# Optimization experiments

Measured on AMD Instinct MI355X. Metric: run time of the kernel, lower is better.

Reference implementation:

```python
"""Bidirectional hybrid encoder trunk: DEPTH pre-norm residual layers, each a single
mixer sub-layer with two parallel token-mixer branches (bidirectional chunkwise mLSTM
and bidirectional RG-LRU), each widened with a SiLU gate path, projected to D_MODEL,
merged by per-channel sigmoid gates computed from the normalised input, followed by one
output projection. A final RMSNorm is applied.

Inputs:  x (BATCH, SEQ, D_MODEL) float32 plus per-layer parameters (leading DEPTH axis).
Output:  (BATCH, SEQ, D_MODEL).
"""
import jax, jax.numpy as jnp
from jax import lax
import numpy as np

D_MODEL = 2048
BATCH = 4
SEQ = 4096
DEPTH = 2

MLSTM_HEADS = 4
MLSTM_QK_DIM = 256
MLSTM_V_DIM = 512
MLSTM_QK_WIDTH = MLSTM_HEADS * MLSTM_QK_DIM
MLSTM_WIDTH = MLSTM_HEADS * MLSTM_V_DIM
CHUNK = 64
N_GATE_COLS = 4 * MLSTM_HEADS
LRU_WIDTH = D_MODEL
LRU_BLOCKS = 16
LRU_BLOCK_DIM = LRU_WIDTH // LRU_BLOCKS
LRU_C = 8.0
CONV_W = 4
CONV_LEFT = 2
N_DIR = 2
NORM_EPS = 1e-6
N_IN = 2 * MLSTM_QK_WIDTH + 3 * MLSTM_WIDTH + N_GATE_COLS + 2 * LRU_WIDTH + 2 * D_MODEL


def _rms_norm(x, g):
    xf = x.astype(jnp.float32)
    y = xf * lax.rsqrt(jnp.mean(xf * xf, axis=-1, keepdims=True) + NORM_EPS)
    return (y * g.astype(jnp.float32)).astype(x.dtype)


def _to_heads(t, head_dim):
    b, s, _ = t.shape
    return t.reshape(b, s, -1, head_dim).transpose(0, 2, 1, 3).astype(jnp.float32)


def _mlstm_one_direction(q, k, v, i_pre, f_pre):
    """Stabilised chunkwise-parallel mLSTM scan in the forward order of the given arrays.
    q, k: (B, H, S, DQK); v: (B, H, S, DV); i_pre, f_pre: (B, H, S). Returns (B, H, S, DV).
    Recurrence: C_t = f_t C_{t-1} + i_t v_t k_t^T, n_t = f_t n_{t-1} + i_t k_t,
    h_t = (C_t q_t) / max(|n_t . q_t|, 1), i_t = exp(i_pre), f_t = sigmoid(f_pre),
    carried with running-max stabiliser m."""
    bsz, nh, s, _ = q.shape
    nc = s // CHUNK

    def chunks(t):
        return jnp.moveaxis(t.reshape((bsz, nh, nc, CHUNK) + t.shape[3:]), 2, 0)

    b_cum = jnp.cumsum(chunks(jax.nn.log_sigmoid(f_pre)), axis=-1)
    lower = jnp.tril(jnp.ones((CHUNK, CHUNK), dtype=bool))

    def step(carry, xs):
        c_st, n_st, m_st = carry
        qc, kc, vc, ic, bc = xs
        d_log = jnp.where(lower, bc[..., :, None] - bc[..., None, :] + ic[..., None, :], -jnp.inf)
        inter_log = bc + m_st[..., None]
        m_row = jnp.maximum(inter_log, jnp.max(d_log, axis=-1))
        w_intra = jnp.exp(d_log - m_row[..., None])
        w_inter = jnp.exp(inter_log - m_row)
        scores = jnp.einsum('bhjk,bhsk->bhjs', qc, kc) * w_intra
        num = (jnp.einsum('bhjs,bhsv->bhjv', scores, vc)
               + w_inter[..., None] * jnp.einsum('bhjk,bhvk->bhjv', qc, c_st))
        den = jnp.sum(scores, axis=-1) + w_inter * jnp.einsum('bhjk,bhk->bhj', qc, n_st)
        h = num / jnp.maximum(jnp.abs(den), jnp.exp(-m_row))[..., None]
        g_tot = bc[..., -1]
        w_log = g_tot[..., None] - bc + ic
        m_new = jnp.maximum(g_tot + m_st, jnp.max(w_log, axis=-1))
        w_k = jnp.exp(w_log - m_new[..., None])
        decay = jnp.exp(g_tot + m_st - m_new)
        c_new = decay[..., None, None] * c_st + jnp.einsum('bhsv,bhsk->bhvk', vc * w_k[..., None], kc)
        n_new = decay[..., None] * n_st + jnp.einsum('bhs,bhsk->bhk', w_k, kc)
        return (c_new, n_new, m_new), h

    init = (jnp.zeros((bsz, nh, MLSTM_V_DIM, MLSTM_QK_DIM), jnp.float32),
            jnp.zeros((bsz, nh, MLSTM_QK_DIM), jnp.float32),
            jnp.zeros((bsz, nh), jnp.float32))
    _, h = lax.scan(step, init, (chunks(q), chunks(k), chunks(v), chunks(i_pre), b_cum))
    return jnp.moveaxis(h, 0, 2).reshape(bsz, nh, s, MLSTM_V_DIM)


def _mlstm_branch(q_p, k_p, v_p, o_p, z_p, gif_p, b_if, head_g):
    bsz, s, _ = v_p.shape
    q = _to_heads(q_p, MLSTM_QK_DIM)
    k = _to_heads(k_p, MLSTM_QK_DIM) * (MLSTM_QK_DIM ** -0.5)
    v = _to_heads(v_p, MLSTM_V_DIM)
    gates = (gif_p.astype(jnp.float32) + b_if.astype(jnp.float32)).transpose(0, 2, 1)
    i_f, i_b, f_f, f_b = jnp.split(gates, 4, axis=1)
    flip = lambda t: jnp.flip(t, axis=2)
    h_fwd = _mlstm_one_direction(q, k, v, i_f, f_f)
    h_bwd = flip(_mlstm_one_direction(flip(q), flip(k), flip(v), flip(i_b), flip(f_b)))
    h = h_fwd + h_bwd
    h = h * lax.rsqrt(jnp.mean(h * h, axis=-1, keepdims=True) + NORM_EPS)
    h = h.transpose(0, 2, 1, 3).reshape(bsz, s, MLSTM_WIDTH) * head_g.astype(jnp.float32)
    h = h * jax.nn.sigmoid(o_p.astype(jnp.float32)) * jax.nn.silu(z_p.astype(jnp.float32))
    return h.astype(v_p.dtype)


def _rglru_one_direction(xc, w_r, b_r, w_i, b_i, lam, reverse):
    bsz, s, w = xc.shape
    xb = xc.reshape(bsz, s, LRU_BLOCKS, LRU_BLOCK_DIM)
    r = jax.nn.sigmoid(jnp.einsum('bsnc,ncd->bsnd', xb, w_r.astype(jnp.float32)).reshape(bsz, s, w)
                       + b_r.astype(jnp.float32))
    i = jax.nn.sigmoid(jnp.einsum('bsnc,ncd->bsnd', xb, w_i.astype(jnp.float32)).reshape(bsz, s, w)
                       + b_i.astype(jnp.float32))
    log_a = -LRU_C * r * jax.nn.softplus(-lam.astype(jnp.float32))
    a = jnp.exp(log_a)
    u = jnp.sqrt(-jnp.expm1(2.0 * log_a)) * (i * xc)

    def combine(left, right):
        a1, b1 = left
        a2, b2 = right
        return a1 * a2, a2 * b1 + b2

    _, h = lax.associative_scan(combine, (a, u), reverse=reverse, axis=1)
    return h


def _rglru_branch(x_p, z_p, conv_w, conv_b, w_rg, b_rg, lam):
    s = x_p.shape[1]
    xf = x_p.astype(jnp.float32)
    xpad = jnp.pad(xf, ((0, 0), (CONV_LEFT, CONV_W - 1 - CONV_LEFT), (0, 0)))
    cw = conv_w.astype(jnp.float32)
    xc = conv_b.astype(jnp.float32) + sum(xpad[:, t:t + s] * cw[t] for t in range(CONV_W))
    h = (_rglru_one_direction(xc, w_rg[0, 0], b_rg[0, 0], w_rg[0, 1], b_rg[0, 1], lam[0], False)
         + _rglru_one_direction(xc, w_rg[1, 0], b_rg[1, 0], w_rg[1, 1], b_rg[1, 1], lam[1], True))
    return (h * jax.nn.silu(z_p.astype(jnp.float32))).astype(x_p.dtype)


def _hybrid_layer(x, norm_g, w_in, b_if, head_g, conv_w, conv_b, w_rg, b_rg, lam,
                  w_branch_a, w_branch_b, w_out):
    h = _rms_norm(x, norm_g)
    proj = jnp.einsum('bsd,dn->bsn', h, w_in.astype(h.dtype))
    sizes = [MLSTM_QK_WIDTH, MLSTM_QK_WIDTH, MLSTM_WIDTH, MLSTM_WIDTH, MLSTM_WIDTH,
             N_GATE_COLS, LRU_WIDTH, LRU_WIDTH, D_MODEL]
    cuts = [int(c) for c in np.cumsum(sizes)]
    q_p, k_p, v_p, o_p, za_p, gif_p, xb_p, zb_p, ga_p, gb_p = jnp.split(proj, cuts, axis=-1)
    ya = _mlstm_branch(q_p, k_p, v_p, o_p, za_p, gif_p, b_if, head_g)
    yb = _rglru_branch(xb_p, zb_p, conv_w, conv_b, w_rg, b_rg, lam)
    ya = jnp.einsum('bsw,wd->bsd', ya, w_branch_a.astype(ya.dtype))
    yb = jnp.einsum('bsw,wd->bsd', yb, w_branch_b.astype(yb.dtype))
    merged = (jax.nn.sigmoid(ga_p.astype(jnp.float32)) * ya.astype(jnp.float32)
              + jax.nn.sigmoid(gb_p.astype(jnp.float32)) * yb.astype(jnp.float32)).astype(x.dtype)
    return x + jnp.einsum('bsd,de->bse', merged, w_out.astype(x.dtype))


def setup_inputs(seed: int = 0) -> dict:
    key = jax.random.key(seed)
    ks = jax.random.split(key, 16)
    f32 = jnp.float32
    nrm = lambda k, shape, scale: jax.random.normal(k, shape, f32) * scale
    x = jax.random.normal(ks[0], (BATCH, SEQ, D_MODEL), f32)
    norm_g = 1.0 + nrm(ks[1], (DEPTH, D_MODEL), 0.02)
    w_in = nrm(ks[2], (DEPTH, D_MODEL, N_IN), D_MODEL ** -0.5)
    i_bias = nrm(ks[3], (DEPTH, 2 * MLSTM_HEADS), 0.1)
    f_bias = 3.0 + 3.0 * jax.random.uniform(ks[4], (DEPTH, 2 * MLSTM_HEADS), f32)
    b_if = jnp.concatenate([i_bias, f_bias], axis=-1)
    head_g = 1.0 + nrm(ks[5], (DEPTH, MLSTM_WIDTH), 0.02)
    conv_w = nrm(ks[6], (DEPTH, CONV_W, LRU_WIDTH), CONV_W ** -0.5)
    conv_b = nrm(ks[7], (DEPTH, LRU_WIDTH), 0.02)
    w_rg = nrm(ks[8], (DEPTH, N_DIR, 2, LRU_BLOCKS, LRU_BLOCK_DIM, LRU_BLOCK_DIM), LRU_BLOCK_DIM ** -0.5)
    b_rg = nrm(ks[9], (DEPTH, N_DIR, 2, LRU_WIDTH), 0.02)
    u = jax.random.uniform(ks[10], (DEPTH, N_DIR, LRU_WIDTH), f32, 0.9, 0.999)
    lru_lambda = jnp.log(u) - jnp.log1p(-u)
    w_branch_a = nrm(ks[11], (DEPTH, MLSTM_WIDTH, D_MODEL), MLSTM_WIDTH ** -0.5)
    w_branch_b = nrm(ks[12], (DEPTH, LRU_WIDTH, D_MODEL), LRU_WIDTH ** -0.5)
    w_out = nrm(ks[13], (DEPTH, D_MODEL, D_MODEL), D_MODEL ** -0.5)
    final_g = 1.0 + nrm(ks[14], (D_MODEL,), 0.02)
    return {"x": x, "norm_g": norm_g, "w_in": w_in, "b_if": b_if, "head_g": head_g,
            "conv_w": conv_w, "conv_b": conv_b, "w_rg": w_rg, "b_rg": b_rg,
            "lru_lambda": lru_lambda, "w_branch_a": w_branch_a, "w_branch_b": w_branch_b,
            "w_out": w_out, "final_g": final_g}


def reference(x, norm_g, w_in, b_if, head_g, conv_w, conv_b, w_rg, b_rg, lru_lambda,
              w_branch_a, w_branch_b, w_out, final_g):
    h = x
    for layer in range(DEPTH):
        h = _hybrid_layer(h, norm_g[layer], w_in[layer], b_if[layer], head_g[layer],
                          conv_w[layer], conv_b[layer], w_rg[layer], b_rg[layer],
                          lru_lambda[layer], w_branch_a[layer], w_branch_b[layer], w_out[layer])
    return _rms_norm(h, final_g)
```

## Files before the change

kernel.hip:

```cpp
#include <hip/hip_runtime.h>
#include <hip/hip_cooperative_groups.h>
#include <cstdio>
#include <cstdint>
namespace cg = cooperative_groups;

#ifndef PROBE_DUP
#define PROBE_DUP 0
#endif
#ifndef COOP
#define COOP 1
#endif

typedef unsigned short u16;
using bf16x8 = __attribute__((ext_vector_type(8))) short;
using u16x4 = __attribute__((ext_vector_type(4))) unsigned short;
using f32x4 = __attribute__((ext_vector_type(4))) float;
using f32x16 = __attribute__((ext_vector_type(16))) float;

constexpr int T = 16384, SEQ = 4096, DM = 2048, NIN = 16400;
constexpr float EPS = 1e-6f;
constexpr size_t MiB = 1ull << 20;
constexpr size_t WS_WT0 = 0;
constexpr size_t WS_WT1 = 64 * MiB;
constexpr size_t WS_WSM = 128 * MiB;
constexpr size_t WSM_STRIDE = 27 * MiB;
constexpr size_t WS_Q = 182 * MiB, WS_K = 214 * MiB, WS_KT = 246 * MiB, WS_VT = 278 * MiB, WS_O = 342 * MiB,
                 WS_ZA = 406 * MiB, WS_XBP = 470 * MiB, WS_ZB = 534 * MiB, WS_GA = 598 * MiB, WS_GB = 662 * MiB,
                 WS_XB16 = 726 * MiB,
                 WS_LHF = 790 * MiB, WS_LHB = 854 * MiB, WS_RS = 918 * MiB, WS_GATES = 918 * MiB + 65536,
                 WS_END = 920 * MiB;
constexpr int LDS_BYTES = 160 * 1024;

struct Params {
  const float *x, *norm_g, *w_in, *b_if, *head_g, *conv_w, *conv_b, *w_rg, *b_rg, *lam, *w_a, *w_b, *w_o, *final_g;
  float* out;
  unsigned char* ws;
};

__device__ __forceinline__ u16 f2bf(float f) {
  uint32_t u = __float_as_uint(f);
  u += 0x7fffu + ((u >> 16) & 1u);
  return (u16)(u >> 16);
}
typedef unsigned u32x4 __attribute__((ext_vector_type(4)));
__device__ __forceinline__ unsigned cvt_pk_bf16(float lo, float hi) {
  unsigned r;
  asm volatile("v_cvt_pk_bf16_f32 %0, %1, %2" : "=v"(r) : "v"(lo), "v"(hi));
  return r;
}
__device__ __forceinline__ float bf2f(u16 h) { return __uint_as_float(((uint32_t)h) << 16); }
__device__ __forceinline__ int fresh_lane() {
  int l;
  asm volatile("v_mbcnt_lo_u32_b32 %0, -1, 0\n\tv_mbcnt_hi_u32_b32 %0, -1, %0" : "=v"(l));
  return l & 63;
}
#define TID_DECL const int tid = wave * 64 + fresh_lane()
__device__ __forceinline__ float sigmoidf_(float x) { return 1.f / (1.f + __expf(-x)); }

__device__ __forceinline__ void tconv_tile(const float* __restrict__ src, long ld_src, int k0, int n0s, u16* __restrict__ dst,
                           long ld_dst, int n0d, const float* __restrict__ rowscale, float cs, float* tile, int wave) {
  TID_DECL;
  {
    const int c4 = tid & 31, r = tid >> 5;
#pragma unroll
    for (int i = 0; i < 8; ++i) {
      int kl = r + 16 * i;
      float4 v = *(const float4*)(src + (long)(k0 + kl) * ld_src + n0s + c4 * 4);
      float sc = cs * (rowscale ? rowscale[k0 + kl] : 1.f);
      float* t = tile + kl * 129 + c4 * 4;
      t[0] = v.x * sc; t[1] = v.y * sc; t[2] = v.z * sc; t[3] = v.w * sc;
    }
  }
  __syncthreads();
#pragma unroll
  for (int i = 0; i < 4; ++i) {
    const int id = tid + 512 * i, nl = id >> 4, kc = id & 15;
    const float* t = tile + (kc * 8) * 129 + nl;
    u32x4 wv;
    wv.x = cvt_pk_bf16(t[0], t[129]);
    wv.y = cvt_pk_bf16(t[2 * 129], t[3 * 129]);
    wv.z = cvt_pk_bf16(t[4 * 129], t[5 * 129]);
    wv.w = cvt_pk_bf16(t[6 * 129], t[7 * 129]);
    *(u32x4*)(dst + (long)(n0d + nl) * ld_dst + k0 + kc * 8) = wv;
  }
  __syncthreads();
}

__device__ __forceinline__ void phase_convert(const Params& p, char* lds, int wave) {
  TID_DECL;
  float* tile = (float*)lds;
  constexpr int PER_LAYER = 2048 + 768 + 64 + 1;
  for (int it = blockIdx.x; it < 2 * PER_LAYER; it += gridDim.x) {
    int l = it / PER_LAYER, r = it % PER_LAYER;
    unsigned char* wsm = p.ws + WS_WSM + (size_t)l * WSM_STRIDE;
    if (r < 2048) {
      int kt = r & 15, nt = r >> 4;
      int n0d = nt * 128, n0s = n0d < 8192 ? n0d : n0d + 16;
      float cs = (n0d >= 1024 && n0d < 2048) ? 0.0625f : 1.f;
      u16* dst = (u16*)(p.ws + (l ? WS_WT1 : WS_WT0));
      tconv_tile(p.w_in + (size_t)l * DM * NIN, NIN, kt * 128, n0s, dst, DM, n0d, p.norm_g + l * DM, cs, tile, wave);
    } else if (r < 2048 + 768) {
      int q = r - 2048, which = q >> 8, tt = q & 255, kt = tt & 15, nt = tt >> 4;
      const float* src = (which == 0 ? p.w_a : which == 1 ? p.w_b : p.w_o) + (size_t)l * DM * DM;
      u16* dst = (u16*)(wsm + (size_t)which * 8 * MiB);
      tconv_tile(src, DM, kt * 128, nt * 128, dst, DM, nt * 128, nullptr, 1.f, tile, wave);
    } else if (r < 2048 + 768 + 64) {
      int mat = r - 2048 - 768;
      const float* src = p.w_rg + ((size_t)l * 64 + mat) * 16384;
      u16* dst = (u16*)(wsm + 24 * MiB) + (size_t)mat * 16384;
      tconv_tile(src, 128, 0, 0, dst, 128, 0, nullptr, 1.f, tile, wave);
    } else {
      u16* dst = (u16*)(wsm + 26 * MiB);
      const float* src = p.w_in + (size_t)l * DM * NIN;
      for (int i = tid; i < 16 * DM; i += 512) {
        int j = i >> 11, k = i & 2047;
        dst[i] = f2bf(src[(size_t)k * NIN + 8192 + j] * p.norm_g[l * DM + k]);
      }
    }
  }
}

__device__ __forceinline__ void phase_rowpass(const Params& p, int layer, const float* __restrict__ xin, int wave) {
  int lane = fresh_lane(), wid = wave;
  int gw = blockIdx.x * 8 + wid, nw = gridDim.x * 8;
  int r = lane & 15, q = lane >> 4;
  u16* xb16 = (u16*)(p.ws + WS_XB16);
  float* rs = (float*)(p.ws + WS_RS);
  float* gates = (float*)(p.ws + WS_GATES);
  const u16* wg = (const u16*)(p.ws + WS_WSM + (size_t)layer * WSM_STRIDE + 26 * MiB);
  for (int rt = gw; rt < T / 16; rt += nw) {
    int row = rt * 16 + r;
    const float* xr = xin + (size_t)row * DM + q * 8;
    f32x4 acc = {0.f, 0.f, 0.f, 0.f};
    float ss = 0.f;
#pragma unroll 4
    for (int kk = 0; kk < 64; ++kk) {
      float4 a0 = *(const float4*)(xr + kk * 32);
      float4 a1 = *(const float4*)(xr + kk * 32 + 4);
      ss += a0.x * a0.x + a0.y * a0.y + a0.z * a0.z + a0.w * a0.w + a1.x * a1.x + a1.y * a1.y + a1.z * a1.z + a1.w * a1.w;
      bf16x8 af;
      af[0] = (short)f2bf(a0.x); af[1] = (short)f2bf(a0.y); af[2] = (short)f2bf(a0.z); af[3] = (short)f2bf(a0.w);
      af[4] = (short)f2bf(a1.x); af[5] = (short)f2bf(a1.y); af[6] = (short)f2bf(a1.z); af[7] = (short)f2bf(a1.w);
      *(bf16x8*)(xb16 + (size_t)row * DM + kk * 32 + q * 8) = af;
      bf16x8 bfr = *(const bf16x8*)(wg + (size_t)r * DM + kk * 32 + q * 8);
      acc = __builtin_amdgcn_mfma_f32_16x16x32_bf16(af, bfr, acc, 0, 0, 0);
    }
    ss += __shfl_xor(ss, 16);
    ss += __shfl_xor(ss, 32);
    float rsv = rsqrtf(ss * (1.f / DM) + EPS);
    if (q == 0) rs[row] = rsv;
    float bias = p.b_if[layer * 16 + r];
#pragma unroll
    for (int j = 0; j < 4; ++j) {
      float rr = __shfl(rsv, q * 4 + j);
      gates[(size_t)(rt * 16 + q * 4 + j) * 16 + r] = acc[j] * rr + bias;
    }
  }
}

__device__ __forceinline__ void phase_final(const Params& p, int wave) {
  int lane = fresh_lane(), wid = wave;
  int gw = blockIdx.x * 8 + wid, nw = gridDim.x * 8;
  for (int row = gw; row < T; row += nw) {
    float* xr = p.out + (size_t)row * DM;
    float4 v[8];
    float ss = 0.f;
#pragma unroll
    for (int i = 0; i < 8; ++i) {
      v[i] = *(const float4*)(xr + i * 256 + lane * 4);
      ss += v[i].x * v[i].x + v[i].y * v[i].y + v[i].z * v[i].z + v[i].w * v[i].w;
    }
#pragma unroll
    for (int o = 32; o >= 1; o >>= 1) ss += __shfl_xor(ss, o);
    float rsv = rsqrtf(ss * (1.f / DM) + EPS);
#pragma unroll
    for (int i = 0; i < 8; ++i) {
      float4 g = *(const float4*)(p.final_g + i * 256 + lane * 4);
      float4 o4;
      o4.x = v[i].x * rsv * g.x; o4.y = v[i].y * rsv * g.y; o4.z = v[i].z * rsv * g.z; o4.w = v[i].w * rsv * g.w;
      *(float4*)(xr + i * 256 + lane * 4) = o4;
    }
  }
}

#define LAS __attribute__((address_space(3)))
constexpr int BM = 256, BK = 64, HALF = 128, HTB = HALF * BK * 2, GK = 2048;
typedef f32x4 acc_t[2][2][4][2];
__device__ __forceinline__ int lds_byte(int r, int c) {
  const int st = (r >> 4) * 2 + (c >> 5), rr = r & 15, cc = c & 31, ob = rr * 64 + cc * 2;
  return st * 1024 + (ob ^ (((ob >> 9) & 1) << 5));
}
__device__ __forceinline__ void stage_rc(int b, int& R, int& C) {
  const int st = b / 1024, sb = b % 1024, swz = sb ^ (((sb >> 9) & 1) << 5);
  R = (st >> 1) * 16 + swz / 64;
  C = (st & 1) * 32 + (swz % 64) / 2;
}
__device__ __forceinline__ int perm32(int rho) { const int n = rho >> 4, i = rho & 15; return 8 * (i >> 2) + 4 * n + (i & 3); }
struct Unit { int pm, pn, aux; const char* A; const char* B; };

__device__ __forceinline__ void tile_map(int wgid, int nM, int nN, int& pm, int& pn) {
  int nwg = nM * nN;
  int q = nwg / 8, r = nwg % 8, xcd = wgid % 8, off = wgid / 8;
  wgid = (xcd < r ? xcd * (q + 1) : r * (q + 1) + (xcd - r) * q) + off;
  int nig = 8 * nN, gid = wgid / nig, fm = gid * 8, gsz = min(nM - fm, 8);
  pm = fm + ((wgid % nig) % gsz);
  pn = (wgid % nig) / gsz;
}

template <class Epi, class Sched>
__device__ __forceinline__ void gemm_stream(char* lds_, const Sched& S, const Epi& E, int wave) {
  LAS unsigned char* lds = (LAS unsigned char*)lds_;
  const int lane = fresh_lane(), tid = wave * 64 + lane, wid = wave, wr = wid >> 2, wc = wid & 3, fr = lane & 15, fq = lane >> 4;
  constexpr int K = GK, nt = K / BK;
  unsigned voffA[2], voffB[2];
#pragma unroll
  for (int i = 0; i < 2; ++i) {
    int R, C;
    stage_rc(tid * 16 + i * 8192, R, C);
    const int Rb = Epi::PERM ? ((R & ~31) + perm32(R & 31)) : R;
    voffA[i] = (unsigned)(R * K + C) * 2u;
    voffB[i] = (unsigned)(Rb * K + C) * 2u;
  }
  constexpr size_t kstep = (size_t)(BK * 2), hstep = (size_t)HALF * K * 2;
  const unsigned ldsw = (unsigned)wid * 1024u;
  const int aoff = lds_byte(wr * 64 + fr, fq * 8), boff = lds_byte(wc * 32 + fr, fq * 8);
#define G_SA(b, h) (((b) * 2 + (h)) * HTB)
#define G_SB(b, h) ((4 + (b) * 2 + (h)) * HTB)
#define G_STAGE(bufoff, gbase, voff)                                                                               \
  do {                                                                                                             \
    _Pragma("unroll") for (int _i = 0; _i < 2; ++_i) __builtin_amdgcn_global_load_lds(                             \
        (const unsigned*)((const char*)(gbase) + (voff)[_i]), (LAS unsigned*)(lds + (bufoff) + ldsw + _i * 8192), 16, 0, 0); \
  } while (0)
#define G_LDA(dst, b, h)                                                                                           \
  do {                                                                                                             \
    _Pragma("unroll") for (int m = 0; m < 4; ++m) _Pragma("unroll") for (int k = 0; k < 2; ++k) dst[m][k] =        \
        *(const LAS bf16x8*)(lds + G_SA(b, h) + aoff + m * 2048 + k * 1024);                                       \
  } while (0)
#define G_LDB(dst, b, h)                                                                                           \
  do {                                                                                                             \
    _Pragma("unroll") for (int n = 0; n < 2; ++n) _Pragma("unroll") for (int k = 0; k < 2; ++k) dst[n][k] =        \
        *(const LAS bf16x8*)(lds + G_SB(b, h) + boff + n * 2048 + k * 1024);                                       \
  } while (0)
#define G_MMA(ai, bj, At_, Bt_)                                                                                    \
  do {                                                                                                             \
    __builtin_amdgcn_s_setprio(1);                                                                                 \
    _Pragma("unroll") for (int m = 0; m < 4; ++m) _Pragma("unroll") for (int n = 0; n < 2; ++n)                    \
        _Pragma("unroll") for (int k = 0; k < 2; ++k) acc[ai][bj][m][n] =                                          \
            __builtin_amdgcn_mfma_f32_16x16x32_bf16(Bt_[n][k], At_[m][k], acc[ai][bj][m][n], 0, 0, 0);            \
    __builtin_amdgcn_s_setprio(0);                                                                                 \
  } while (0)
#define G_WAIT_V(n) asm volatile("s_waitcnt vmcnt(" #n ")" ::: "memory")
#define G_WAIT_L(n) asm volatile("s_waitcnt lgkmcnt(" #n ")" ::: "memory")
#define G_BAR __builtin_amdgcn_s_barrier()
#define G_SCHED __builtin_amdgcn_sched_barrier(0)
#define G_ZERO_ACC()                                                                                               \
  do {                                                                                                             \
    _Pragma("unroll") for (int a = 0; a < 2; ++a) _Pragma("unroll") for (int b = 0; b < 2; ++b)                    \
        _Pragma("unroll") for (int m = 0; m < 4; ++m) _Pragma("unroll") for (int n = 0; n < 2; ++n)                \
            acc[a][b][m][n] = (f32x4){0.f, 0.f, 0.f, 0.f};                                                         \
  } while (0)
  Unit cur, nxt;
  int ui = 0;
  if (!S.next(0, cur)) return;
  acc_t acc;
  G_ZERO_ACC();
  bf16x8 At[4][2], B0[2][2], B1[2][2];
  const char* cA = cur.A;
  const char* cB = cur.B;
  G_STAGE(G_SB(0, 0), cB, voffB); G_STAGE(G_SA(0, 0), cA, voffA); G_STAGE(G_SB(0, 1), cB + hstep, voffB); G_STAGE(G_SA(0, 1), cA + hstep, voffA);
  if (wr == 1) G_BAR;
  G_WAIT_V(4); G_BAR;
  G_STAGE(G_SB(1, 0), cB + kstep, voffB); G_STAGE(G_SA(1, 0), cA + kstep, voffA); G_STAGE(G_SB(1, 1), cB + hstep + kstep, voffB);
  G_WAIT_V(6); G_BAR;
  for (;;) {
    const bool has_next = S.next(ui + 1, nxt);
    const char* nA = has_next ? nxt.A : cA;
    const char* nB = has_next ? nxt.B : cB;
    for (int t = 0; t < nt; t += 2) {
      const bool last = (t == nt - 2);
      const char* a1 = cA + (size_t)(t + 1) * kstep;
      const char* a2 = last ? nA : cA + (size_t)(t + 2) * kstep;
      const char* b2 = last ? nB : cB + (size_t)(t + 2) * kstep;
      const char* a3 = a2 + kstep;
      const char* b3 = b2 + kstep;
      G_LDB(B0, 0, 0); G_SCHED; G_LDA(At, 0, 0); G_STAGE(G_SA(1, 1), a1 + hstep, voffA);
      G_WAIT_L(8); G_BAR; G_WAIT_L(0); G_MMA(0, 0, At, B0); G_BAR; G_SCHED;
      G_LDB(B1, 0, 1); G_STAGE(G_SB(0, 0), b2, voffB);
      G_BAR; G_WAIT_L(0); G_MMA(0, 1, At, B1); G_BAR;
      G_LDA(At, 0, 1); G_STAGE(G_SA(0, 0), a2, voffA);
      G_BAR; G_WAIT_L(0); G_MMA(1, 0, At, B0); G_BAR; G_SCHED;
      G_STAGE(G_SB(0, 1), b2 + hstep, voffB);
      G_WAIT_V(6); G_BAR; G_MMA(1, 1, At, B1); G_BAR;
      G_LDB(B0, 1, 0); G_SCHED; G_LDA(At, 1, 0); G_STAGE(G_SA(0, 1), a2 + hstep, voffA);
      G_WAIT_L(8); G_BAR; G_WAIT_L(0); G_MMA(0, 0, At, B0); G_BAR; G_SCHED;
      G_LDB(B1, 1, 1); G_STAGE(G_SB(1, 0), b3, voffB);
      G_BAR; G_WAIT_L(0); G_MMA(0, 1, At, B1); G_BAR;
      G_LDA(At, 1, 1); G_STAGE(G_SA(1, 0), a3, voffA);
      G_BAR; G_WAIT_L(0); G_MMA(1, 0, At, B0); G_BAR; G_SCHED;
      G_STAGE(G_SB(1, 1), b3 + hstep, voffB);
      G_WAIT_V(6); G_BAR; G_MMA(1, 1, At, B1); G_BAR;
    }
    const bool zero = E(acc, cur, wr, wc, fr, fq);
    if (!has_next) break;
    if (zero) G_ZERO_ACC();
    cur = nxt; cA = nA; cB = nB; ++ui;
  }
  G_WAIT_V(0);
  if (wr == 0) G_BAR;
  G_BAR;
#undef G_SA
#undef G_SB
#undef G_STAGE
#undef G_LDA
#undef G_LDB
#undef G_MMA
}

struct SchedIn {
  const char* A; const char* B; int G, c;
  __device__ __forceinline__ bool next(int i, Unit& u) const {
    const int L = i * G + c;
    if (L >= 64 * 64) return false;
    tile_map(L, 64, 64, u.pm, u.pn);
    u.aux = 0;
    u.A = A + (size_t)u.pm * 256 * GK * 2;
    u.B = B + (size_t)u.pn * 256 * GK * 2;
    return true;
  }
};
struct EpiIn {
  static constexpr bool PERM = true;
  unsigned char* ws; const float* rs;
  __device__ __forceinline__ bool operator()(const acc_t& acc, const Unit& u, int wr, int wc, int fr, int fq) const {
    const int bcol = u.pn * 256;
    const int seg = bcol < 1024 ? 0 : bcol < 2048 ? 1 : bcol < 4096 ? 2 : 3 + (bcol - 4096) / 2048;
    const int cbase = seg == 0 ? 0 : seg == 1 ? 1024 : seg == 2 ? 2048 : 4096 + (seg - 3) * 2048;
    const int w = seg < 2 ? 1024 : 2048;
    const size_t off_rm = seg == 0 ? WS_Q : seg == 1 ? WS_K : seg == 3 ? WS_O : seg == 4 ? WS_ZA : seg == 5 ? WS_XBP
                        : seg == 6 ? WS_ZB : seg == 7 ? WS_GA : WS_GB;
    const int row0 = u.pm * 256 + wr * 64 + fr, col0 = bcol - cbase + wc * 32 + 8 * fq;
    u16* dst_rm = (u16*)(ws + off_rm);
    u16* dst_t = (u16*)(ws + (seg == 1 ? WS_KT : WS_VT));
#pragma unroll
    for (int ai = 0; ai < 2; ++ai)
#pragma unroll
      for (int m = 0; m < 4; ++m) {
        const int row = row0 + ai * HALF + m * 16;
        const float sc = rs[row];
#pragma unroll
        for (int bj = 0; bj < 2; ++bj) {
          f32x4 v0 = acc[ai][bj][m][0] * sc, v1 = acc[ai][bj][m][1] * sc;
          u32x4 wv;
          wv.x = cvt_pk_bf16(v0[0], v0[1]); wv.y = cvt_pk_bf16(v0[2], v0[3]);
          wv.z = cvt_pk_bf16(v1[0], v1[1]); wv.w = cvt_pk_bf16(v1[2], v1[3]);
          const int col = col0 + bj * HALF;
          if (seg != 2) *(u32x4*)(dst_rm + (size_t)row * w + col) = wv;
          if (seg == 1 || seg == 2) {
            u16* d = dst_t + ((size_t)(row >> 6) * w + col) * 64 + (row & 63);
            d[0] = (u16)(wv.x & 0xffff); d[64] = (u16)(wv.x >> 16); d[128] = (u16)(wv.y & 0xffff); d[192] = (u16)(wv.y >> 16);
            d[256] = (u16)(wv.z & 0xffff); d[320] = (u16)(wv.z >> 16); d[384] = (u16)(wv.w & 0xffff); d[448] = (u16)(wv.w >> 16);
          }
        }
        __builtin_amdgcn_sched_barrier(0);
      }
    return true;
  }
};
__device__ __forceinline__ void phase_inproj(const Params& p, int layer, char* lds, int wave) {
  SchedIn S{(const char*)(p.ws + WS_XB16), (const char*)(p.ws + (layer ? WS_WT1 : WS_WT0)), (int)gridDim.x, (int)blockIdx.x};
  EpiIn E{p.ws, (const float*)(p.ws + WS_RS)};
  gemm_stream(lds, S, E, wave);
}

struct SchedBr {
  const char *YA, *YB, *WA, *WB; int G, c;
  __device__ __forceinline__ bool next(int i, Unit& u) const {
    const int L = (i >> 1) * G + c;
    if (L >= 64 * 8) return false;
    tile_map(L, 64, 8, u.pm, u.pn);
    u.aux = i & 1;
    u.A = (u.aux ? YA : YB) + (size_t)u.pm * 256 * GK * 2;
    u.B = (u.aux ? WA : WB) + (size_t)u.pn * 256 * GK * 2;
    return true;
  }
};
struct EpiBr {
  static constexpr bool PERM = true;
  const u16 *GA, *GB; u16* MG;
  __device__ __forceinline__ bool operator()(acc_t& acc, const Unit& u, int wr, int wc, int fr, int fq) const {
    const int row0 = u.pm * 256 + wr * 64 + fr, col0 = u.pn * 256 + wc * 32 + 8 * fq;
#pragma unroll
    for (int ai = 0; ai < 2; ++ai)
#pragma unroll
      for (int m = 0; m < 4; ++m) {
#pragma unroll
        for (int bj = 0; bj < 2; ++bj) {
          const size_t idx = (size_t)(row0 + ai * HALF + m * 16) * DM + col0 + bj * HALF;
          bf16x8 ga = *(const bf16x8*)(GA + idx);
          if (u.aux == 0) {
            bf16x8 gb = *(const bf16x8*)(GB + idx);
#pragma unroll
            for (int e = 0; e < 8; ++e) {
              float ea = __expf(-bf2f((u16)ga[e])), eb = __expf(-bf2f((u16)gb[e]));
              acc[ai][bj][m][e >> 2][e & 3] *= (1.f + ea) * __builtin_amdgcn_rcpf(1.f + eb);
            }
          } else {
            float o[8];
#pragma unroll
            for (int e = 0; e < 8; ++e) o[e] = acc[ai][bj][m][e >> 2][e & 3] * __builtin_amdgcn_rcpf(1.f + __expf(-bf2f((u16)ga[e])));
            u32x4 wv;
            wv.x = cvt_pk_bf16(o[0], o[1]); wv.y = cvt_pk_bf16(o[2], o[3]); wv.z = cvt_pk_bf16(o[4], o[5]); wv.w = cvt_pk_bf16(o[6], o[7]);
            *(u32x4*)(MG + idx) = wv;
          }
        }
        __builtin_amdgcn_sched_barrier(0);
      }
    return u.aux != 0;
  }
};
__device__ __forceinline__ void phase_branch(const Params& p, int layer, char* lds, int wave) {
  const char* wsm = (const char*)(p.ws + WS_WSM + (size_t)layer * WSM_STRIDE);
  SchedBr S{(const char*)(p.ws + WS_ZA), (const char*)(p.ws + WS_ZB), wsm, wsm + 8 * MiB, (int)gridDim.x, (int)blockIdx.x};
  EpiBr E{(const u16*)(p.ws + WS_GA), (const u16*)(p.ws + WS_GB), (u16*)(p.ws + WS_O)};
  gemm_stream(lds, S, E, wave);
}

struct SchedOut {
  const char *A, *B; int G, c;
  __device__ __forceinline__ bool next(int i, Unit& u) const {
    const int L = i * G + c;
    if (L >= 64 * 8) return false;
    tile_map(L, 64, 8, u.pm, u.pn);
    u.aux = 0;
    u.A = A + (size_t)u.pm * 256 * GK * 2;
    u.B = B + (size_t)u.pn * 256 * GK * 2;
    return true;
  }
};
struct EpiOut {
  static constexpr bool PERM = false;
  const float* xres; float* out;
  __device__ __forceinline__ bool operator()(const acc_t& acc, const Unit& u, int wr, int wc, int fr, int fq) const {
    const int row0 = u.pm * 256 + wr * 64 + fr, col0 = u.pn * 256 + wc * 32 + 4 * fq;
#pragma unroll
    for (int ai = 0; ai < 2; ++ai)
#pragma unroll
      for (int m = 0; m < 4; ++m) {
        const size_t rb = (size_t)(row0 + ai * HALF + m * 16) * DM + col0;
#pragma unroll
        for (int bj = 0; bj < 2; ++bj)
#pragma unroll
          for (int n = 0; n < 2; ++n) {
            const size_t idx = rb + bj * HALF + n * 16;
            f32x4 xv = *(const f32x4*)(xres + idx);
            *(f32x4*)(out + idx) = xv + acc[ai][bj][m][n];
          }
        __builtin_amdgcn_sched_barrier(0);
      }
    return true;
  }
};
__device__ __forceinline__ void phase_outproj(const Params& p, int layer, char* lds, int wave) {
  SchedOut S{(const char*)(p.ws + WS_O), (const char*)(p.ws + WS_WSM + (size_t)layer * WSM_STRIDE + 16 * MiB), (int)gridDim.x, (int)blockIdx.x};
  EpiOut E{layer == 0 ? p.x : p.out, p.out};
  gemm_stream(lds, S, E, wave);
}

#define MFMA32(a, b, c) __builtin_amdgcn_mfma_f32_32x32x16_bf16(a, b, c, 0, 0, 0)
#define MFMA16(a, b, c) __builtin_amdgcn_mfma_f32_16x16x32_bf16(a, b, c, 0, 0, 0)

__device__ __forceinline__ void mlstm_item(const Params& p, int layer, int grp, int slice, char* lds, int wave) {
  const int b = grp >> 3, hd = (grp >> 1) & 3, dir = grp & 1;
  const int lane = fresh_lane(), tid = wave * 64 + lane, w = wave, r = lane & 31, h = lane >> 5;
  u16* Qs = (u16*)lds;
  u16* Ks = Qs + 64 * 264;
  u16* Kt = Ks + 64 * 264;
  u16* Vt = Kt + 256 * 72;
  u16* Ps = Vt + 64 * 72;
  u16* Cb = Ps + 64 * 72;
  float* vec = (float*)(Cb + 64 * 264);
  float* v_qn = vec + 656, *v_den = vec + 720, *v_n = vec + 784;
  float* Xch = (float*)Ks;
  const u16* gq = (const u16*)(p.ws + WS_Q);
  const u16* gk = (const u16*)(p.ws + WS_K);
  const u16* gkt = (const u16*)(p.ws + WS_KT);
  const u16* gvt = (const u16*)(p.ws + WS_VT);
  const float* gates = (const float*)(p.ws + WS_GATES);
  u16* hdst = (u16*)(p.ws + (dir ? WS_WT0 : WS_XB16));

  bf16x8 pq[4], pk[4], pkt[4], pv;
  float g_i = 0.f, g_f = 0.f, m_st = 0.f;
  const int gw = dir ? 2 : 1;
#define ML_ISSUE(st_)                                                                                          \
  do {                                                                                                         \
    const int chunk_ = dir ? 63 - (st_) : (st_);                                                               \
    const size_t tok_ = (size_t)b * SEQ + chunk_ * 64;                                                         \
    if (w == gw) {                                                                                             \
      const float* gp = gates + (tok_ + (dir ? 63 - lane : lane)) * 16;                                        \
      g_i = gp[dir * 4 + hd];                                                                                  \
      g_f = gp[8 + dir * 4 + hd];                                                                              \
    }                                                                                                          \
    _Pragma("unroll") for (int i = 0; i < 4; ++i) {                                                            \
      int idx = tid + 512 * i, row = idx >> 5, c16 = idx & 31;                                                 \
      pq[i] = *(const bf16x8*)(gq + (tok_ + row) * 1024 + hd * 256 + c16 * 8);                                 \
      pk[i] = *(const bf16x8*)(gk + (tok_ + row) * 1024 + hd * 256 + c16 * 8);                                 \
    }                                                                                                          \
    _Pragma("unroll") for (int i = 0; i < 4; ++i) {                                                            \
      int idx = tid + 512 * i, row = idx >> 3, c16 = idx & 7;                                                  \
      pkt[i] = *(const bf16x8*)(gkt + ((tok_ >> 6) * 1024 + hd * 256 + row) * 64 + c16 * 8);                   \
    }                                                                                                          \
    pv = *(const bf16x8*)(gvt + ((tok_ >> 6) * 2048 + hd * 512 + slice * 64 + (tid >> 3)) * 64 + (tid & 7) * 8); \
  } while (0)
#define ML_GATES(vb_)                                                                                          \
  do {                                                                                                         \
    float* vb = vec + (vb_) * 328;                                                                             \
    const int L = lane, pos = dir ? 63 - L : L;                                                                \
    float lf = fminf(g_f, 0.f) - log1pf(__expf(-fabsf(g_f)));                                                  \
    float bc = lf;                                                                                             \
    _Pragma("unroll") for (int o = 1; o < 64; o <<= 1) { float t = __shfl_up(bc, o); if (L >= o) bc += t; }    \
    float a = g_i - bc;                                                                                        \
    float cm = a;                                                                                              \
    _Pragma("unroll") for (int o = 1; o < 64; o <<= 1) { float t = __shfl_up(cm, o); if (L >= o) cm = fmaxf(cm, t); } \
    float c = fmaxf(m_st, cm);                                                                                 \
    float gtot = __shfl(bc, 63), c63 = __shfl(c, 63);                                                          \
    vb[pos] = a; vb[64 + pos] = c; vb[128 + pos] = __expf(m_st - c); vb[192 + pos] = __expf(-(c + bc));        \
    vb[256 + pos] = __expf(a - c63);                                                                           \
    if (L == 0) vb[320] = __expf(m_st - c63);                                                                  \
    m_st = gtot + c63;                                                                                         \
  } while (0)

  __syncthreads();
  ML_ISSUE(0);
  for (int i = tid; i < 64 * 264; i += 512) Cb[i] = 0;
  if (tid < 256) v_n[tid] = 0.f;
  f32x16 accC[2];
#pragma unroll
  for (int i = 0; i < 16; ++i) { accC[0][i] = 0.f; accC[1][i] = 0.f; }
  if (w == gw) ML_GATES(0);

  for (int st = 0; st < 64; ++st) {
    const int chunk = dir ? 63 - st : st;
    const size_t tok0 = (size_t)b * SEQ + chunk * 64;
    const float* v_a = vec + (st & 1) * 328, *v_c = v_a + 64, *v_wi = v_a + 128, *v_en = v_a + 192, *v_wk = v_a + 256,
               *v_sc = v_a + 320;
    __syncthreads();
#pragma unroll
    for (int i = 0; i < 4; ++i) {
      int idx = tid + 512 * i, row = idx >> 5, c16 = idx & 31;
      *(bf16x8*)(Qs + row * 264 + c16 * 8) = pq[i];
      *(bf16x8*)(Ks + row * 264 + c16 * 8) = pk[i];
    }
#pragma unroll
    for (int i = 0; i < 4; ++i) {
      int idx = tid + 512 * i, row = idx >> 3, c16 = idx & 7;
      *(bf16x8*)(Kt + row * 72 + c16 * 8) = pkt[i];
    }
    *(bf16x8*)(Vt + (tid >> 3) * 72 + (tid & 7) * 8) = pv;
    if (st + 1 < 64) ML_ISSUE(st + 1);
    __syncthreads();
    if (w < 4) {
      int jb = w >> 1, sb = w & 1;
      bool skip = dir ? (sb < jb) : (sb > jb);
      f32x16 sacc;
#pragma unroll
      for (int i = 0; i < 16; ++i) sacc[i] = 0.f;
      if (!skip) {
#pragma unroll 4
        for (int kk = 0; kk < 16; ++kk) {
          bf16x8 af = *(const bf16x8*)(Qs + (jb * 32 + r) * 264 + kk * 16 + h * 8);
          bf16x8 bfr = *(const bf16x8*)(Ks + (sb * 32 + r) * 264 + kk * 16 + h * 8);
          sacc = MFMA32(af, bfr, sacc);
        }
      }
      int s = sb * 32 + r;
      float as_ = v_a[s];
#pragma unroll
      for (int reg = 0; reg < 16; ++reg) {
        int j = jb * 32 + (reg & 3) + 8 * (reg >> 2) + 4 * h;
        bool valid = dir ? (s >= j) : (s <= j);
        float pv_ = (valid && !skip) ? sacc[reg] * __expf(as_ - v_c[j]) : 0.f;
        Ps[j * 72 + s] = f2bf(pv_);
      }
      if (w == gw && st + 1 < 64) ML_GATES((st + 1) & 1);
    } else {
      int t2 = tid - 256, j = t2 >> 2, part = t2 & 3;
      float sum = 0.f;
#pragma unroll
      for (int k8 = 0; k8 < 8; ++k8) {
        bf16x8 qv = *(const bf16x8*)(Qs + j * 264 + part * 64 + k8 * 8);
        float4 n0 = *(const float4*)(v_n + part * 64 + k8 * 8), n1 = *(const float4*)(v_n + part * 64 + k8 * 8 + 4);
        sum += bf2f((u16)qv[0]) * n0.x + bf2f((u16)qv[1]) * n0.y + bf2f((u16)qv[2]) * n0.z + bf2f((u16)qv[3]) * n0.w +
               bf2f((u16)qv[4]) * n1.x + bf2f((u16)qv[5]) * n1.y + bf2f((u16)qv[6]) * n1.z + bf2f((u16)qv[7]) * n1.w;
      }
      sum += __shfl_xor(sum, 1);
      sum += __shfl_xor(sum, 2);
      if (part == 0) v_qn[j] = sum;
    }
    __syncthreads();
    {
      int t = w & 3, jb = t >> 1, vb = t & 1, kh = w >> 2;
      f32x16 acc;
#pragma unroll
      for (int i = 0; i < 16; ++i) acc[i] = 0.f;
#pragma unroll 4
      for (int kk = kh * 8; kk < kh * 8 + 8; ++kk) {
        bf16x8 af = *(const bf16x8*)(Qs + (jb * 32 + r) * 264 + kk * 16 + h * 8);
        bf16x8 bfr = *(const bf16x8*)(Cb + (vb * 32 + r) * 264 + kk * 16 + h * 8);
        acc = MFMA32(af, bfr, acc);
      }
#pragma unroll
      for (int reg = 0; reg < 16; ++reg) acc[reg] *= v_wi[jb * 32 + (reg & 3) + 8 * (reg >> 2) + 4 * h];
#pragma unroll
      for (int ss = kh * 2; ss < kh * 2 + 2; ++ss) {
        bf16x8 af = *(const bf16x8*)(Ps + (jb * 32 + r) * 72 + ss * 16 + h * 8);
        bf16x8 bfr = *(const bf16x8*)(Vt + (vb * 32 + r) * 72 + ss * 16 + h * 8);
        acc = MFMA32(af, bfr, acc);
      }
      if (kh == 1) {
#pragma unroll
        for (int reg = 0; reg < 16; ++reg) Xch[t * 1024 + reg * 64 + lane] = acc[reg];
        int t2 = tid - 256, j = t2 >> 2, part = t2 & 3;
        float sum = 0.f;
#pragma unroll
        for (int k8 = 0; k8 < 2; ++k8) {
          bf16x8 pv_ = *(const bf16x8*)(Ps + j * 72 + part * 16 + k8 * 8);
#pragma unroll
          for (int e = 0; e < 8; ++e) sum += bf2f((u16)pv_[e]);
        }
        sum += __shfl_xor(sum, 1);
        sum += __shfl_xor(sum, 2);
        if (part == 0) v_den[j] = sum + v_wi[j] * v_qn[j];
      }
      __syncthreads();
      if (kh == 0) {
#pragma unroll
        for (int reg = 0; reg < 16; ++reg) {
          int j = jb * 32 + (reg & 3) + 8 * (reg >> 2) + 4 * h;
          float num = acc[reg] + Xch[t * 1024 + reg * 64 + lane];
          float dn = fmaxf(fabsf(v_den[j]), v_en[j]);
          hdst[(tok0 + j) * DM + hd * 512 + slice * 64 + vb * 32 + r] = f2bf(num * __builtin_amdgcn_rcpf(dn));
        }
      }
    }
    {
      int row = tid >> 3, c16 = tid & 7;
      bf16x8 vv = *(const bf16x8*)(Vt + row * 72 + c16 * 8);
      float4 w0 = *(const float4*)(v_wk + c16 * 8), w1 = *(const float4*)(v_wk + c16 * 8 + 4);
      vv[0] = (short)f2bf(bf2f((u16)vv[0]) * w0.x); vv[1] = (short)f2bf(bf2f((u16)vv[1]) * w0.y);
      vv[2] = (short)f2bf(bf2f((u16)vv[2]) * w0.z); vv[3] = (short)f2bf(bf2f((u16)vv[3]) * w0.w);
      vv[4] = (short)f2bf(bf2f((u16)vv[4]) * w1.x); vv[5] = (short)f2bf(bf2f((u16)vv[5]) * w1.y);
      vv[6] = (short)f2bf(bf2f((u16)vv[6]) * w1.z); vv[7] = (short)f2bf(bf2f((u16)vv[7]) * w1.w);
      *(bf16x8*)(Vt + row * 72 + c16 * 8) = vv;
      if (tid >= 256) {
        int k = tid - 256;
        float sum = v_sc[0] * v_n[k];
#pragma unroll
        for (int k8 = 0; k8 < 8; ++k8) {
          bf16x8 kv = *(const bf16x8*)(Kt + k * 72 + k8 * 8);
          float4 x0 = *(const float4*)(v_wk + k8 * 8), x1 = *(const float4*)(v_wk + k8 * 8 + 4);
          sum += bf2f((u16)kv[0]) * x0.x + bf2f((u16)kv[1]) * x0.y + bf2f((u16)kv[2]) * x0.z + bf2f((u16)kv[3]) * x0.w +
                 bf2f((u16)kv[4]) * x1.x + bf2f((u16)kv[5]) * x1.y + bf2f((u16)kv[6]) * x1.z + bf2f((u16)kv[7]) * x1.w;
        }
        v_n[k] = sum;
      }
    }
    __syncthreads();
    {
      float decay = v_sc[0];
#pragma unroll
      for (int i = 0; i < 16; ++i) { accC[0][i] *= decay; accC[1][i] *= decay; }
#pragma unroll
      for (int ss = 0; ss < 4; ++ss) {
        bf16x8 af = *(const bf16x8*)(Kt + (32 * w + r) * 72 + ss * 16 + h * 8);
        bf16x8 b0 = *(const bf16x8*)(Vt + (r) * 72 + ss * 16 + h * 8);
        bf16x8 b1 = *(const bf16x8*)(Vt + (32 + r) * 72 + ss * 16 + h * 8);
        accC[0] = MFMA32(af, b0, accC[0]);
        accC[1] = MFMA32(af, b1, accC[1]);
      }
#pragma unroll
      for (int vb = 0; vb < 2; ++vb)
#pragma unroll
        for (int g = 0; g < 4; ++g) {
          u16x4 pk4 = {f2bf(accC[vb][4 * g]), f2bf(accC[vb][4 * g + 1]), f2bf(accC[vb][4 * g + 2]), f2bf(accC[vb][4 * g + 3])};
          *(u16x4*)(Cb + (vb * 32 + r) * 264 + 32 * w + 8 * g + 4 * h) = pk4;
        }
    }
  }
  __syncthreads();
#undef ML_ISSUE
#undef ML_GATES
}

template <int dir>
__device__ __forceinline__ void lru_item(const Params& p, int layer, int item, char* lds, int wave) {
  const int b = item >> 6, blk = (item >> 2) & 15, half = item & 1;
  const int lane = fresh_lane(), tid = wave * 64 + lane, w = wave, c = lane & 15, q = lane >> 4;
  const u16* xbp = (const u16*)(p.ws + WS_XBP);
  u16* hdst = (u16*)(p.ws + (dir ? WS_LHB : WS_LHF));
  __syncthreads();
  if (w >= 4) {
    const int t2 = tid - 256, cg = t2 & 15, tq = t2 >> 4;
    float cw[4][8], cbias[8];
#pragma unroll
    for (int e = 0; e < 8; ++e) {
      int ch = blk * 128 + cg * 8 + e;
      cbias[e] = p.conv_b[layer * DM + ch];
#pragma unroll
      for (int tap = 0; tap < 4; ++tap) cw[tap][e] = p.conv_w[(layer * 4 + tap) * DM + ch];
    }
    bf16x8 px[7];
#define LRU_LOAD(ti_)                                                                                      \
  do {                                                                                                     \
    const int s0_ = (dir ? 63 - (ti_) : (ti_)) * 64 + 4 * tq - 2;                                          \
    _Pragma("unroll") for (int rr = 0; rr < 7; ++rr) {                                                     \
      int sp_ = s0_ + rr;                                                                                  \
      bf16x8 z = {0, 0, 0, 0, 0, 0, 0, 0};                                                                 \
      px[rr] = (sp_ >= 0 && sp_ < SEQ) ? *(const bf16x8*)(xbp + ((size_t)b * SEQ + sp_) * DM + blk * 128 + cg * 8) : z; \
    }                                                                                                      \
  } while (0)
#define LRU_CONV(buf_)                                                                                     \
  do {                                                                                                     \
    u16* xcb = (u16*)(lds + (buf_) * 17408);                                                               \
    float* xcf = (float*)(lds + 34816 + (buf_) * 17408);                                                   \
    _Pragma("unroll") for (int tk = 0; tk < 4; ++tk) {                                                     \
      float xc[8];                                                                                         \
      _Pragma("unroll") for (int e = 0; e < 8; ++e) {                                                      \
        xc[e] = cbias[e] + cw[0][e] * bf2f((u16)px[tk][e]) + cw[1][e] * bf2f((u16)px[tk + 1][e]) +         \
                cw[2][e] * bf2f((u16)px[tk + 2][e]) + cw[3][e] * bf2f((u16)px[tk + 3][e]);                 \
      }                                                                                                    \
      bf16x8 o8;                                                                                           \
      _Pragma("unroll") for (int e = 0; e < 8; ++e) o8[e] = (short)f2bf(xc[e]);                            \
      const int tt = 4 * tq + tk;                                                                          \
      *(bf16x8*)(xcb + tt * 136 + cg * 8) = o8;                                                            \
      if ((cg >> 3) == half) {                                                                             \
        float* d = xcf + tt * 68 + (cg & 7) * 8;                                                           \
        *(float4*)d = make_float4(xc[0], xc[1], xc[2], xc[3]);                                             \
        *(float4*)(d + 4) = make_float4(xc[4], xc[5], xc[6], xc[7]);                                       \
      }                                                                                                    \
    }                                                                                                      \
  } while (0)
    LRU_LOAD(0);
    LRU_CONV(0);
    LRU_LOAD(1);
    __syncthreads();
    for (int ti = 0; ti < 64; ++ti) {
      if (ti + 1 < 64) {
        LRU_CONV((ti + 1) & 1);
        if (ti + 2 < 64) LRU_LOAD(ti + 2);
      }
      __syncthreads();
    }
#undef LRU_LOAD
#undef LRU_CONV
  } else {
    bf16x8 Br[4], Bi[4];
    const int chl = half * 64 + 16 * w + c, ch = blk * 128 + chl;
    const u16* wrg = (const u16*)(p.ws + WS_WSM + (size_t)layer * WSM_STRIDE + 24 * MiB);
    const u16* wr_ = wrg + ((size_t)((dir * 2 + 0) * 16 + blk)) * 16384 + chl * 128;
    const u16* wi_ = wrg + ((size_t)((dir * 2 + 1) * 16 + blk)) * 16384 + chl * 128;
#pragma unroll
    for (int kk = 0; kk < 4; ++kk) {
      Br[kk] = *(const bf16x8*)(wr_ + kk * 32 + q * 8);
      Bi[kk] = *(const bf16x8*)(wi_ + kk * 32 + q * 8);
    }
    const float br = p.b_rg[((layer * 2 + dir) * 2 + 0) * DM + ch];
    const float bi = p.b_rg[((layer * 2 + dir) * 2 + 1) * DM + ch];
    const float lam = p.lam[(layer * 2 + dir) * DM + ch];
    const float sp8 = -8.f * (fmaxf(-lam, 0.f) + log1pf(__expf(-fabsf(lam))));
    float carry = 0.f;
    __syncthreads();
    for (int ti = 0; ti < 64; ++ti) {
      const int tile = dir ? 63 - ti : ti, s0 = tile * 64;
      const u16* xcb = (const u16*)(lds + (ti & 1) * 17408);
      const float* xcf = (const float*)(lds + 34816 + (ti & 1) * 17408);
      f32x4 ar[4], ai_[4];
#pragma unroll
      for (int m = 0; m < 4; ++m) {
        ar[m] = f32x4{0.f, 0.f, 0.f, 0.f};
        ai_[m] = f32x4{0.f, 0.f, 0.f, 0.f};
#pragma unroll
        for (int kk = 0; kk < 4; ++kk) {
          bf16x8 af = *(const bf16x8*)(xcb + (16 * m + c) * 136 + kk * 32 + q * 8);
          ar[m] = MFMA16(af, Br[kk], ar[m]);
          ai_[m] = MFMA16(af, Bi[kk], ai_[m]);
        }
      }
#pragma unroll
      for (int mi = 0; mi < 4; ++mi) {
        const int m = dir ? 3 - mi : mi;
        float a_[4], u_[4];
#pragma unroll
        for (int i = 0; i < 4; ++i) {
          float rg = sigmoidf_(ar[m][i] + br), ig = sigmoidf_(ai_[m][i] + bi);
          float a = __expf(sp8 * rg);
          float xv = xcf[(16 * m + 4 * q + i) * 68 + 16 * w + c];
          a_[i] = a;
          u_[i] = sqrtf(fmaxf(1.f - a * a, 0.f)) * ig * xv;
        }
        float A4 = a_[0] * a_[1] * a_[2] * a_[3];
        float hv[4];
        if (!dir) {
          float U4 = ((u_[0] * a_[1] + u_[1]) * a_[2] + u_[2]) * a_[3] + u_[3];
          float hin = carry;
#pragma unroll
          for (int qq = 0; qq < 3; ++qq) {
            float Aq = __shfl(A4, qq * 16 + c), Uq = __shfl(U4, qq * 16 + c);
            if (qq < q) hin = Aq * hin + Uq;
          }
          hv[0] = a_[0] * hin + u_[0];
          hv[1] = a_[1] * hv[0] + u_[1];
          hv[2] = a_[2] * hv[1] + u_[2];
          hv[3] = a_[3] * hv[2] + u_[3];
          carry = __shfl(hv[3], 48 + c);
        } else {
          float U4 = ((u_[3] * a_[2] + u_[2]) * a_[1] + u_[1]) * a_[0] + u_[0];
          float hin = carry;
#pragma unroll
          for (int qq = 3; qq > 0; --qq) {
            float Aq = __shfl(A4, qq * 16 + c), Uq = __shfl(U4, qq * 16 + c);
            if (qq > q) hin = Aq * hin + Uq;
          }
          hv[3] = a_[3] * hin + u_[3];
          hv[2] = a_[2] * hv[3] + u_[2];
          hv[1] = a_[1] * hv[2] + u_[1];
          hv[0] = a_[0] * hv[1] + u_[0];
          carry = __shfl(hv[0], c);
        }
#pragma unroll
        for (int i = 0; i < 4; ++i)
          hdst[((size_t)b * SEQ + s0 + 16 * m + 4 * q + i) * DM + ch] = f2bf(hv[i]);
      }
      __syncthreads();
    }
  }
  __syncthreads();
}

__device__ __forceinline__ void phase_mixers(const Params& p, int layer, char* lds, int wave) {
  for (int it = blockIdx.x; it < 512; it += gridDim.x) {
    if (it < 256) {
      int j = it >> 3;
      mlstm_item(p, layer, (it & 7) * 4 + (j >> 3), j & 7, lds, wave);
    } else {
      if (((it - 256) >> 1) & 1) lru_item<1>(p, layer, it - 256, lds, wave);
      else lru_item<0>(p, layer, it - 256, lds, wave);
    }
  }
}

template <bool PROBE = false>
__device__ __forceinline__ void phase_post(const Params& p, int layer, int wave) {
  int lane = fresh_lane(), wid = wave;
  int gw = blockIdx.x * 8 + wid, nw = gridDim.x * 8;
  const u16* hf = (const u16*)(p.ws + WS_XB16);
  const u16* hb = (const u16*)(p.ws + WS_WT0);
  const u16* lf = (const u16*)(p.ws + WS_LHF);
  const u16* lb = (const u16*)(p.ws + WS_LHB);
  const u16* o = (const u16*)(p.ws + WS_O);
  u16* za = (u16*)(p.ws + WS_ZA);
  u16* zb = (u16*)(p.ws + WS_ZB);
  for (int wi0 = gw; wi0 < T * 4; wi0 += 2 * nw) {
    bf16x8 f8[2], b8[2], o8[2], z8[2], lf8[2], lb8[2], zb8[2];
    size_t off[2];
#pragma unroll
    for (int u = 0; u < 2; ++u) {
      int wi = wi0 + u * nw;
      off[u] = (size_t)(wi >> 2) * DM + (wi & 3) * 512 + lane * 8;
      f8[u] = *(const bf16x8*)(hf + off[u]); b8[u] = *(const bf16x8*)(hb + off[u]);
      o8[u] = *(const bf16x8*)(o + off[u]); z8[u] = *(const bf16x8*)(za + off[u]);
      lf8[u] = *(const bf16x8*)(lf + off[u]); lb8[u] = *(const bf16x8*)(lb + off[u]); zb8[u] = *(const bf16x8*)(zb + off[u]);
    }
#pragma unroll
    for (int u = 0; u < 2; ++u) {
      int wi = wi0 + u * nw;
      int col = (wi & 3) * 512 + lane * 8;
      float hv[8], ss = 0.f;
#pragma unroll
      for (int e = 0; e < 8; ++e) { hv[e] = bf2f((u16)f8[u][e]) + bf2f((u16)b8[u][e]); ss += hv[e] * hv[e]; }
#pragma unroll
      for (int s = 32; s >= 1; s >>= 1) ss += __shfl_xor(ss, s);
      float rn = rsqrtf(ss * (1.f / 512.f) + EPS);
      const float4 hg0 = *(const float4*)(p.head_g + layer * DM + col), hg1 = *(const float4*)(p.head_g + layer * DM + col + 4);
      const float hg[8] = {hg0.x, hg0.y, hg0.z, hg0.w, hg1.x, hg1.y, hg1.z, hg1.w};
      float ya[8], yb[8];
#pragma unroll
      for (int e = 0; e < 8; ++e) {
        float ov = bf2f((u16)o8[u][e]), zv = bf2f((u16)z8[u][e]);
        ya[e] = hv[e] * rn * hg[e] * zv * __builtin_amdgcn_rcpf((1.f + __expf(-ov)) * (1.f + __expf(-zv)));
        float zbv = bf2f((u16)zb8[u][e]);
        yb[e] = (bf2f((u16)lf8[u][e]) + bf2f((u16)lb8[u][e])) * zbv * __builtin_amdgcn_rcpf(1.f + __expf(-zbv));
      }
      u32x4 wa, wb;
      wa.x = cvt_pk_bf16(ya[0], ya[1]); wa.y = cvt_pk_bf16(ya[2], ya[3]); wa.z = cvt_pk_bf16(ya[4], ya[5]); wa.w = cvt_pk_bf16(ya[6], ya[7]);
      wb.x = cvt_pk_bf16(yb[0], yb[1]); wb.y = cvt_pk_bf16(yb[2], yb[3]); wb.z = cvt_pk_bf16(yb[4], yb[5]); wb.w = cvt_pk_bf16(yb[6], yb[7]);
      *(u32x4*)((PROBE ? (u16*)(p.ws + WS_Q) : za) + off[u]) = wa;
      *(u32x4*)((PROBE ? (u16*)(p.ws + WS_Q + 64 * MiB) : zb) + off[u]) = wb;
    }
  }
}

constexpr int NPHASE = 13;
#define PH(n, code)                         \
  if (ph_lo <= (n) && (n) < ph_hi) {        \
    if ((n) > ph_lo) cg::this_grid().sync(); \
    code;                                   \
  }
__global__ void __launch_bounds__(512, 2) mega(Params p, int ph_lo, int ph_hi) {
  extern __shared__ __attribute__((aligned(16))) char lds[];
  const int wave = __builtin_amdgcn_readfirstlane(threadIdx.x >> 6);
  PH(0, { phase_convert(p, lds, wave); if (PROBE_DUP == 5) phase_convert(p, lds, wave); phase_rowpass(p, 0, p.x, wave); })
  PH(1, { phase_inproj(p, 0, lds, wave); if (PROBE_DUP == 1) { __syncthreads(); phase_inproj(p, 0, lds, wave); } })
  PH(2, { phase_mixers(p, 0, lds, wave);
          if (PROBE_DUP == 2) { int j = blockIdx.x >> 3; mlstm_item(p, 0, (blockIdx.x & 7) * 4 + (j >> 3), j & 7, lds, wave); }
          if (PROBE_DUP == 3) { if ((blockIdx.x >> 1) & 1) lru_item<1>(p, 0, blockIdx.x, lds, wave); else lru_item<0>(p, 0, blockIdx.x, lds, wave); } })
  PH(3, { if (PROBE_DUP == 8) phase_post<true>(p, 0, wave); phase_post(p, 0, wave); })
  PH(4, { phase_branch(p, 0, lds, wave); if (PROBE_DUP == 4) { __syncthreads(); phase_branch(p, 0, lds, wave); } })
  PH(5, phase_outproj(p, 0, lds, wave))
  PH(6, { phase_rowpass(p, 1, p.out, wave);
          if (PROBE_DUP == 6) phase_rowpass(p, 1, p.out, wave);
          if (PROBE_DUP == 7) { for (int i = 0; i < 10; ++i) cg::this_grid().sync(); } })
  PH(7, phase_inproj(p, 1, lds, wave))
  PH(8, phase_mixers(p, 1, lds, wave))
  PH(9, phase_post(p, 1, wave))
  PH(10, phase_branch(p, 1, lds, wave))
  PH(11, phase_outproj(p, 1, lds, wave))
  PH(12, phase_final(p, wave))
}

extern "C" void kernel_launch(void* const* d_in, const int* in_sizes, int n_in, void* d_out, int out_size, void* d_ws,
                              size_t ws_size, hipStream_t stream) {
  static int grid = 0;
  if (grid == 0) {
    if (ws_size < WS_END) { fprintf(stderr, "workspace too small: %zu < %zu\n", ws_size, (size_t)WS_END); grid = -1; return; }
    int dev = 0, cus = 0, per_cu = 0;
    hipGetDevice(&dev);
    hipDeviceGetAttribute(&cus, hipDeviceAttributeMultiprocessorCount, dev);
    if (hipFuncSetAttribute((const void*)mega, hipFuncAttributeMaxDynamicSharedMemorySize, LDS_BYTES) != hipSuccess) {
      fprintf(stderr, "hipFuncSetAttribute failed\n"); grid = -1; return;
    }
    hipOccupancyMaxActiveBlocksPerMultiprocessor(&per_cu, (const void*)mega, 512, LDS_BYTES);
    if (per_cu < 1) { fprintf(stderr, "occupancy query says %d\n", per_cu); per_cu = 1; }
    (void)hipGetLastError();
    grid = cus * 1;
  }
  if (grid < 0) return;
  Params p{};
  p.x = (const float*)d_in[0]; p.norm_g = (const float*)d_in[1]; p.w_in = (const float*)d_in[2];
  p.b_if = (const float*)d_in[3]; p.head_g = (const float*)d_in[4]; p.conv_w = (const float*)d_in[5];
  p.conv_b = (const float*)d_in[6]; p.w_rg = (const float*)d_in[7]; p.b_rg = (const float*)d_in[8];
  p.lam = (const float*)d_in[9]; p.w_a = (const float*)d_in[10]; p.w_b = (const float*)d_in[11];
  p.w_o = (const float*)d_in[12]; p.final_g = (const float*)d_in[13];
  p.out = (float*)d_out; p.ws = (unsigned char*)d_ws;
#if COOP
  int lo = 0, hi = NPHASE;
  void* args[] = {&p, &lo, &hi};
  hipError_t e = hipLaunchCooperativeKernel((const void*)mega, dim3(grid), dim3(512), args, LDS_BYTES, stream);
  if (e != hipSuccess) fprintf(stderr, "cooperative launch failed: %s (grid %d)\n", hipGetErrorString(e), grid);
#else
  for (int ph = 0; ph < NPHASE; ++ph) hipLaunchKernelGGL(mega, dim3(grid), dim3(512), LDS_BYTES, stream, p, ph, ph + 1);
#endif
}
```

Before: 5.045 ms.

## Add XCD-hierarchical grid barrier and restructure mLSTM/LRU epilogues and mixer scheduling

Replaces the cooperative-groups grid sync with a custom two-level barrier: blocks first count within their XCD, then one representative per XCD arrives at a top-level counter. The barrier state lives in a new workspace region that is zeroed before each launch. The change also stages the gate weights in LDS for the first rowpass and swaps MFMA operand order in the mLSTM so results come out with packed bf16 stores. It reworks the LRU scan to use all waves with a two-half carry exchange and pairs mLSTM and LRU work items in one loop, and batches epilogue loads ahead of compute. The custom barrier relies on spin-waits with a timeout, which risks correctness or hangs if XCD ids or block counts behave unexpectedly.

Result: faster. 4.444 ms, median of 2 (-11.9%).

```diff
diff --git a/kernel.hip b/kernel.hip
--- a/kernel.hip
+++ b/kernel.hip
@@ -28,7 +28,7 @@
                  WS_ZA = 406 * MiB, WS_XBP = 470 * MiB, WS_ZB = 534 * MiB, WS_GA = 598 * MiB, WS_GB = 662 * MiB,
                  WS_XB16 = 726 * MiB,
                  WS_LHF = 790 * MiB, WS_LHB = 854 * MiB, WS_RS = 918 * MiB, WS_GATES = 918 * MiB + 65536,
-                 WS_END = 920 * MiB;
+                 WS_BAR = 920 * MiB, WS_END = 920 * MiB + 65536;
 constexpr int LDS_BYTES = 160 * 1024;
 
 struct Params {
@@ -43,10 +43,12 @@
   return (u16)(u >> 16);
 }
 typedef unsigned u32x4 __attribute__((ext_vector_type(4)));
+typedef __bf16 bf16x2_t __attribute__((ext_vector_type(2)));
+typedef float f32x2_t __attribute__((ext_vector_type(2)));
 __device__ __forceinline__ unsigned cvt_pk_bf16(float lo, float hi) {
-  unsigned r;
-  asm volatile("v_cvt_pk_bf16_f32 %0, %1, %2" : "=v"(r) : "v"(lo), "v"(hi));
-  return r;
+  f32x2_t f = {lo, hi};
+  bf16x2_t v = __builtin_convertvector(f, bf16x2_t);
+  return __builtin_bit_cast(unsigned, v);
 }
 __device__ __forceinline__ float bf2f(u16 h) { return __uint_as_float(((uint32_t)h) << 16); }
 __device__ __forceinline__ int fresh_lane() {
@@ -55,7 +57,7 @@
   return l & 63;
 }
 #define TID_DECL const int tid = wave * 64 + fresh_lane()
-__device__ __forceinline__ float sigmoidf_(float x) { return 1.f / (1.f + __expf(-x)); }
+__device__ __forceinline__ float sigmoidf_(float x) { return __builtin_amdgcn_rcpf(1.f + __expf(-x)); }
 
 __device__ __forceinline__ void tconv_tile(const float* __restrict__ src, long ld_src, int k0, int n0s, u16* __restrict__ dst,
                            long ld_dst, int n0d, const float* __restrict__ rowscale, float cs, float* tile, int wave) {
@@ -120,8 +122,19 @@
   }
 }
 
-__device__ __forceinline__ void phase_rowpass(const Params& p, int layer, const float* __restrict__ xin, int wave) {
+template <bool LDSWG>
+__device__ __forceinline__ void phase_rowpass(const Params& p, int layer, const float* __restrict__ xin, char* lds, int wave) {
   int lane = fresh_lane(), wid = wave;
+  u16* wgl = (u16*)lds;
+  if (LDSWG) {
+    const float* src = p.w_in + (size_t)layer * DM * NIN + 8192;
+    __syncthreads();
+    for (int idx = wave * 64 + lane; idx < 16 * DM; idx += 512) {
+      int k = idx >> 4, j = idx & 15;
+      wgl[j * 2056 + k] = f2bf(src[(size_t)k * NIN + j] * p.norm_g[layer * DM + k]);
+    }
+    __syncthreads();
+  }
   int gw = blockIdx.x * 8 + wid, nw = gridDim.x * 8;
   int r = lane & 15, q = lane >> 4;
   u16* xb16 = (u16*)(p.ws + WS_XB16);
@@ -142,7 +155,8 @@
       af[0] = (short)f2bf(a0.x); af[1] = (short)f2bf(a0.y); af[2] = (short)f2bf(a0.z); af[3] = (short)f2bf(a0.w);
       af[4] = (short)f2bf(a1.x); af[5] = (short)f2bf(a1.y); af[6] = (short)f2bf(a1.z); af[7] = (short)f2bf(a1.w);
       *(bf16x8*)(xb16 + (size_t)row * DM + kk * 32 + q * 8) = af;
-      bf16x8 bfr = *(const bf16x8*)(wg + (size_t)r * DM + kk * 32 + q * 8);
+      bf16x8 bfr = LDSWG ? *(const bf16x8*)(wgl + r * 2056 + kk * 32 + q * 8)
+                         : *(const bf16x8*)(wg + (size_t)r * DM + kk * 32 + q * 8);
       acc = __builtin_amdgcn_mfma_f32_16x16x32_bf16(af, bfr, acc, 0, 0, 0);
     }
     ss += __shfl_xor(ss, 16);
@@ -341,12 +355,18 @@
     const int row0 = u.pm * 256 + wr * 64 + fr, col0 = bcol - cbase + wc * 32 + 8 * fq;
     u16* dst_rm = (u16*)(ws + off_rm);
     u16* dst_t = (u16*)(ws + (seg == 1 ? WS_KT : WS_VT));
+    float scv[2][4];
+#pragma unroll
+    for (int ai = 0; ai < 2; ++ai)
+#pragma unroll
+      for (int m = 0; m < 4; ++m) scv[ai][m] = rs[row0 + ai * HALF + m * 16];
+    __builtin_amdgcn_sched_barrier(0);
 #pragma unroll
     for (int ai = 0; ai < 2; ++ai)
 #pragma unroll
       for (int m = 0; m < 4; ++m) {
         const int row = row0 + ai * HALF + m * 16;
-        const float sc = rs[row];
+        const float sc = scv[ai][m];
 #pragma unroll
         for (int bj = 0; bj < 2; ++bj) {
           f32x4 v0 = acc[ai][bj][m][0] * sc, v1 = acc[ai][bj][m][1] * sc;
@@ -361,7 +381,6 @@
             d[256] = (u16)(wv.z & 0xffff); d[320] = (u16)(wv.z >> 16); d[384] = (u16)(wv.w & 0xffff); d[448] = (u16)(wv.w >> 16);
           }
         }
-        __builtin_amdgcn_sched_barrier(0);
       }
     return true;
   }
@@ -390,15 +409,25 @@
   __device__ __forceinline__ bool operator()(acc_t& acc, const Unit& u, int wr, int wc, int fr, int fq) const {
     const int row0 = u.pm * 256 + wr * 64 + fr, col0 = u.pn * 256 + wc * 32 + 8 * fq;
 #pragma unroll
-    for (int ai = 0; ai < 2; ++ai)
-#pragma unroll
-      for (int m = 0; m < 4; ++m) {
+    for (int ai = 0; ai < 2; ++ai) {
+      bf16x8 gav[4][2], gbv[4][2];
+#pragma unroll
+      for (int m = 0; m < 4; ++m)
 #pragma unroll
         for (int bj = 0; bj < 2; ++bj) {
           const size_t idx = (size_t)(row0 + ai * HALF + m * 16) * DM + col0 + bj * HALF;
-          bf16x8 ga = *(const bf16x8*)(GA + idx);
+          gav[m][bj] = *(const bf16x8*)(GA + idx);
+          if (u.aux == 0) gbv[m][bj] = *(const bf16x8*)(GB + idx);
+        }
+      __builtin_amdgcn_sched_barrier(0);
+#pragma unroll
+      for (int m = 0; m < 4; ++m)
+#pragma unroll
+        for (int bj = 0; bj < 2; ++bj) {
+          const size_t idx = (size_t)(row0 + ai * HALF + m * 16) * DM + col0 + bj * HALF;
+          const bf16x8 ga = gav[m][bj];
           if (u.aux == 0) {
-            bf16x8 gb = *(const bf16x8*)(GB + idx);
+            const bf16x8 gb = gbv[m][bj];
 #pragma unroll
             for (int e = 0; e < 8; ++e) {
               float ea = __expf(-bf2f((u16)ga[e])), eb = __expf(-bf2f((u16)gb[e]));
@@ -413,8 +442,8 @@
             *(u32x4*)(MG + idx) = wv;
           }
         }
-        __builtin_amdgcn_sched_barrier(0);
-      }
+      __builtin_amdgcn_sched_barrier(0);
+    }
     return u.aux != 0;
   }
 };
@@ -443,20 +472,25 @@
   __device__ __forceinline__ bool operator()(const acc_t& acc, const Unit& u, int wr, int wc, int fr, int fq) const {
     const int row0 = u.pm * 256 + wr * 64 + fr, col0 = u.pn * 256 + wc * 32 + 4 * fq;
 #pragma unroll
-    for (int ai = 0; ai < 2; ++ai)
-#pragma unroll
-      for (int m = 0; m < 4; ++m) {
-        const size_t rb = (size_t)(row0 + ai * HALF + m * 16) * DM + col0;
+    for (int ai = 0; ai < 2; ++ai) {
+      f32x4 xv[4][2][2];
+#pragma unroll
+      for (int m = 0; m < 4; ++m)
 #pragma unroll
         for (int bj = 0; bj < 2; ++bj)
 #pragma unroll
-          for (int n = 0; n < 2; ++n) {
-            const size_t idx = rb + bj * HALF + n * 16;
-            f32x4 xv = *(const f32x4*)(xres + idx);
-            *(f32x4*)(out + idx) = xv + acc[ai][bj][m][n];
-          }
-        __builtin_amdgcn_sched_barrier(0);
-      }
+          for (int n = 0; n < 2; ++n)
+            xv[m][bj][n] = *(const f32x4*)(xres + (size_t)(row0 + ai * HALF + m * 16) * DM + col0 + bj * HALF + n * 16);
+      __builtin_amdgcn_sched_barrier(0);
+#pragma unroll
+      for (int m = 0; m < 4; ++m)
+#pragma unroll
+        for (int bj = 0; bj < 2; ++bj)
+#pragma unroll
+          for (int n = 0; n < 2; ++n)
+            *(f32x4*)(out + (size_t)(row0 + ai * HALF + m * 16) * DM + col0 + bj * HALF + n * 16) = xv[m][bj][n] + acc[ai][bj][m][n];
+      __builtin_amdgcn_sched_barrier(0);
+    }
     return true;
   }
 };
@@ -567,19 +601,29 @@
       if (!skip) {
 #pragma unroll 4
         for (int kk = 0; kk < 16; ++kk) {
-          bf16x8 af = *(const bf16x8*)(Qs + (jb * 32 + r) * 264 + kk * 16 + h * 8);
-          bf16x8 bfr = *(const bf16x8*)(Ks + (sb * 32 + r) * 264 + kk * 16 + h * 8);
+          bf16x8 af = *(const bf16x8*)(Ks + (sb * 32 + r) * 264 + kk * 16 + h * 8);
+          bf16x8 bfr = *(const bf16x8*)(Qs + (jb * 32 + r) * 264 + kk * 16 + h * 8);
           sacc = MFMA32(af, bfr, sacc);
         }
       }
-      int s = sb * 32 + r;
-      float as_ = v_a[s];
-#pragma unroll
-      for (int reg = 0; reg < 16; ++reg) {
-        int j = jb * 32 + (reg & 3) + 8 * (reg >> 2) + 4 * h;
-        bool valid = dir ? (s >= j) : (s <= j);
-        float pv_ = (valid && !skip) ? sacc[reg] * __expf(as_ - v_c[j]) : 0.f;
-        Ps[j * 72 + s] = f2bf(pv_);
+      const int j = jb * 32 + r;
+      const float cj = v_c[j];
+#pragma unroll
+      for (int g = 0; g < 4; ++g) {
+        const int sg = sb * 32 + 8 * g + 4 * h;
+        const float4 a4 = *(const float4*)(v_a + sg);
+        const float av[4] = {a4.x, a4.y, a4.z, a4.w};
+        float pv_[4];
+#pragma unroll
+        for (int i = 0; i < 4; ++i) {
+          const int s_ = sg + i;
+          const bool valid = (dir ? (s_ >= j) : (s_ <= j)) && !skip;
+          pv_[i] = valid ? sacc[4 * g + i] * __expf(av[i] - cj) : 0.f;
+        }
+        uint2 pk2;
+        pk2.x = cvt_pk_bf16(pv_[0], pv_[1]);
+        pk2.y = cvt_pk_bf16(pv_[2], pv_[3]);
+        *(uint2*)(Ps + j * 72 + sg) = pk2;
       }
       if (w == gw && st + 1 < 64) ML_GATES((st + 1) & 1);
     } else {
@@ -599,46 +643,56 @@
     __syncthreads();
     {
       int t = w & 3, jb = t >> 1, vb = t & 1, kh = w >> 2;
+      const int j = jb * 32 + r;
       f32x16 acc;
 #pragma unroll
       for (int i = 0; i < 16; ++i) acc[i] = 0.f;
 #pragma unroll 4
       for (int kk = kh * 8; kk < kh * 8 + 8; ++kk) {
-        bf16x8 af = *(const bf16x8*)(Qs + (jb * 32 + r) * 264 + kk * 16 + h * 8);
-        bf16x8 bfr = *(const bf16x8*)(Cb + (vb * 32 + r) * 264 + kk * 16 + h * 8);
+        bf16x8 af = *(const bf16x8*)(Cb + (vb * 32 + r) * 264 + kk * 16 + h * 8);
+        bf16x8 bfr = *(const bf16x8*)(Qs + (jb * 32 + r) * 264 + kk * 16 + h * 8);
         acc = MFMA32(af, bfr, acc);
       }
-#pragma unroll
-      for (int reg = 0; reg < 16; ++reg) acc[reg] *= v_wi[jb * 32 + (reg & 3) + 8 * (reg >> 2) + 4 * h];
+      {
+        const float wi = v_wi[j];
+#pragma unroll
+        for (int reg = 0; reg < 16; ++reg) acc[reg] *= wi;
+      }
 #pragma unroll
       for (int ss = kh * 2; ss < kh * 2 + 2; ++ss) {
-        bf16x8 af = *(const bf16x8*)(Ps + (jb * 32 + r) * 72 + ss * 16 + h * 8);
-        bf16x8 bfr = *(const bf16x8*)(Vt + (vb * 32 + r) * 72 + ss * 16 + h * 8);
+        bf16x8 af = *(const bf16x8*)(Vt + (vb * 32 + r) * 72 + ss * 16 + h * 8);
+        bf16x8 bfr = *(const bf16x8*)(Ps + (jb * 32 + r) * 72 + ss * 16 + h * 8);
         acc = MFMA32(af, bfr, acc);
       }
       if (kh == 1) {
 #pragma unroll
         for (int reg = 0; reg < 16; ++reg) Xch[t * 1024 + reg * 64 + lane] = acc[reg];
-        int t2 = tid - 256, j = t2 >> 2, part = t2 & 3;
+        int t2 = tid - 256, jd = t2 >> 2, part = t2 & 3;
         float sum = 0.f;
 #pragma unroll
         for (int k8 = 0; k8 < 2; ++k8) {
-          bf16x8 pv_ = *(const bf16x8*)(Ps + j * 72 + part * 16 + k8 * 8);
+          bf16x8 pv_ = *(const bf16x8*)(Ps + jd * 72 + part * 16 + k8 * 8);
 #pragma unroll
           for (int e = 0; e < 8; ++e) sum += bf2f((u16)pv_[e]);
         }
         sum += __shfl_xor(sum, 1);
         sum += __shfl_xor(sum, 2);
-        if (part == 0) v_den[j] = sum + v_wi[j] * v_qn[j];
+        if (part == 0) v_den[jd] = sum + v_wi[jd] * v_qn[jd];
       }
       __syncthreads();
       if (kh == 0) {
-#pragma unroll
-        for (int reg = 0; reg < 16; ++reg) {
-          int j = jb * 32 + (reg & 3) + 8 * (reg >> 2) + 4 * h;
-          float num = acc[reg] + Xch[t * 1024 + reg * 64 + lane];
-          float dn = fmaxf(fabsf(v_den[j]), v_en[j]);
-          hdst[(tok0 + j) * DM + hd * 512 + slice * 64 + vb * 32 + r] = f2bf(num * __builtin_amdgcn_rcpf(dn));
+        const float inv = __builtin_amdgcn_rcpf(fmaxf(fabsf(v_den[j]), v_en[j]));
+        u16* hrow = hdst + (tok0 + j) * DM + hd * 512 + slice * 64 + vb * 32 + 4 * h;
+#pragma unroll
+        for (int g = 0; g < 4; ++g) {
+          float n0 = (acc[4 * g] + Xch[t * 1024 + (4 * g) * 64 + lane]) * inv;
+          float n1 = (acc[4 * g + 1] + Xch[t * 1024 + (4 * g + 1) * 64 + lane]) * inv;
+          float n2 = (acc[4 * g + 2] + Xch[t * 1024 + (4 * g + 2) * 64 + lane]) * inv;
+          float n3 = (acc[4 * g + 3] + Xch[t * 1024 + (4 * g + 3) * 64 + lane]) * inv;
+          uint2 pk2;
+          pk2.x = cvt_pk_bf16(n0, n1);
+          pk2.y = cvt_pk_bf16(n2, n3);
+          *(uint2*)(hrow + 8 * g) = pk2;
         }
       }
     }
@@ -646,11 +700,12 @@
       int row = tid >> 3, c16 = tid & 7;
       bf16x8 vv = *(const bf16x8*)(Vt + row * 72 + c16 * 8);
       float4 w0 = *(const float4*)(v_wk + c16 * 8), w1 = *(const float4*)(v_wk + c16 * 8 + 4);
-      vv[0] = (short)f2bf(bf2f((u16)vv[0]) * w0.x); vv[1] = (short)f2bf(bf2f((u16)vv[1]) * w0.y);
-      vv[2] = (short)f2bf(bf2f((u16)vv[2]) * w0.z); vv[3] = (short)f2bf(bf2f((u16)vv[3]) * w0.w);
-      vv[4] = (short)f2bf(bf2f((u16)vv[4]) * w1.x); vv[5] = (short)f2bf(bf2f((u16)vv[5]) * w1.y);
-      vv[6] = (short)f2bf(bf2f((u16)vv[6]) * w1.z); vv[7] = (short)f2bf(bf2f((u16)vv[7]) * w1.w);
-      *(bf16x8*)(Vt + row * 72 + c16 * 8) = vv;
+      u32x4 vo;
+      vo.x = cvt_pk_bf16(bf2f((u16)vv[0]) * w0.x, bf2f((u16)vv[1]) * w0.y);
+      vo.y = cvt_pk_bf16(bf2f((u16)vv[2]) * w0.z, bf2f((u16)vv[3]) * w0.w);
+      vo.z = cvt_pk_bf16(bf2f((u16)vv[4]) * w1.x, bf2f((u16)vv[5]) * w1.y);
+      vo.w = cvt_pk_bf16(bf2f((u16)vv[6]) * w1.z, bf2f((u16)vv[7]) * w1.w);
+      *(u32x4*)(Vt + row * 72 + c16 * 8) = vo;
       if (tid >= 256) {
         int k = tid - 256;
         float sum = v_sc[0] * v_n[k];
@@ -681,8 +736,10 @@
       for (int vb = 0; vb < 2; ++vb)
 #pragma unroll
         for (int g = 0; g < 4; ++g) {
-          u16x4 pk4 = {f2bf(accC[vb][4 * g]), f2bf(accC[vb][4 * g + 1]), f2bf(accC[vb][4 * g + 2]), f2bf(accC[vb][4 * g + 3])};
-          *(u16x4*)(Cb + (vb * 32 + r) * 264 + 32 * w + 8 * g + 4 * h) = pk4;
+          uint2 pk4;
+          pk4.x = cvt_pk_bf16(accC[vb][4 * g], accC[vb][4 * g + 1]);
+          pk4.y = cvt_pk_bf16(accC[vb][4 * g + 2], accC[vb][4 * g + 3]);
+          *(uint2*)(Cb + (vb * 32 + r) * 264 + 32 * w + 8 * g + 4 * h) = pk4;
         }
     }
   }
@@ -697,22 +754,21 @@
   const int lane = fresh_lane(), tid = wave * 64 + lane, w = wave, c = lane & 15, q = lane >> 4;
   const u16* xbp = (const u16*)(p.ws + WS_XBP);
   u16* hdst = (u16*)(p.ws + (dir ? WS_LHB : WS_LHF));
-  __syncthreads();
-  if (w >= 4) {
-    const int t2 = tid - 256, cg = t2 & 15, tq = t2 >> 4;
-    float cw[4][8], cbias[8];
-#pragma unroll
-    for (int e = 0; e < 8; ++e) {
-      int ch = blk * 128 + cg * 8 + e;
-      cbias[e] = p.conv_b[layer * DM + ch];
-#pragma unroll
-      for (int tap = 0; tap < 4; ++tap) cw[tap][e] = p.conv_w[(layer * 4 + tap) * DM + ch];
-    }
-    bf16x8 px[7];
+  float* xchg = (float*)(lds + 69632);
+  const int cg = tid & 15, tq = tid >> 4;
+  float cw[4][8], cbias[8];
+#pragma unroll
+  for (int e = 0; e < 8; ++e) {
+    int chn = blk * 128 + cg * 8 + e;
+    cbias[e] = p.conv_b[layer * DM + chn];
+#pragma unroll
+    for (int tap = 0; tap < 4; ++tap) cw[tap][e] = p.conv_w[(layer * 4 + tap) * DM + chn];
+  }
+  bf16x8 px[5];
 #define LRU_LOAD(ti_)                                                                                      \
   do {                                                                                                     \
-    const int s0_ = (dir ? 63 - (ti_) : (ti_)) * 64 + 4 * tq - 2;                                          \
-    _Pragma("unroll") for (int rr = 0; rr < 7; ++rr) {                                                     \
+    const int s0_ = (dir ? 63 - (ti_) : (ti_)) * 64 + 2 * tq - 2;                                          \
+    _Pragma("unroll") for (int rr = 0; rr < 5; ++rr) {                                                     \
       int sp_ = s0_ + rr;                                                                                  \
       bf16x8 z = {0, 0, 0, 0, 0, 0, 0, 0};                                                                 \
       px[rr] = (sp_ >= 0 && sp_ < SEQ) ? *(const bf16x8*)(xbp + ((size_t)b * SEQ + sp_) * DM + blk * 128 + cg * 8) : z; \
@@ -720,41 +776,30 @@
   } while (0)
 #define LRU_CONV(buf_)                                                                                     \
   do {                                                                                                     \
-    u16* xcb = (u16*)(lds + (buf_) * 17408);                                                               \
-    float* xcf = (float*)(lds + 34816 + (buf_) * 17408);                                                   \
-    _Pragma("unroll") for (int tk = 0; tk < 4; ++tk) {                                                     \
+    u16* xcb_ = (u16*)(lds + (buf_) * 17408);                                                              \
+    float* xcf_ = (float*)(lds + 34816 + (buf_) * 17408);                                                  \
+    _Pragma("unroll") for (int tk = 0; tk < 2; ++tk) {                                                     \
       float xc[8];                                                                                         \
       _Pragma("unroll") for (int e = 0; e < 8; ++e) {                                                      \
         xc[e] = cbias[e] + cw[0][e] * bf2f((u16)px[tk][e]) + cw[1][e] * bf2f((u16)px[tk + 1][e]) +         \
                 cw[2][e] * bf2f((u16)px[tk + 2][e]) + cw[3][e] * bf2f((u16)px[tk + 3][e]);                 \
       }                                                                                                    \
-      bf16x8 o8;                                                                                           \
-      _Pragma("unroll") for (int e = 0; e < 8; ++e) o8[e] = (short)f2bf(xc[e]);                            \
-      const int tt = 4 * tq + tk;                                                                          \
-      *(bf16x8*)(xcb + tt * 136 + cg * 8) = o8;                                                            \
+      u32x4 o8;                                                                                            \
+      o8.x = cvt_pk_bf16(xc[0], xc[1]); o8.y = cvt_pk_bf16(xc[2], xc[3]);                                  \
+      o8.z = cvt_pk_bf16(xc[4], xc[5]); o8.w = cvt_pk_bf16(xc[6], xc[7]);                                  \
+      const int tt = 2 * tq + tk;                                                                          \
+      *(u32x4*)(xcb_ + tt * 136 + cg * 8) = o8;                                                            \
       if ((cg >> 3) == half) {                                                                             \
-        float* d = xcf + tt * 68 + (cg & 7) * 8;                                                           \
+        float* d = xcf_ + tt * 68 + (cg & 7) * 8;                                                          \
         *(float4*)d = make_float4(xc[0], xc[1], xc[2], xc[3]);                                             \
         *(float4*)(d + 4) = make_float4(xc[4], xc[5], xc[6], xc[7]);                                       \
       }                                                                                                    \
     }                                                                                                      \
   } while (0)
-    LRU_LOAD(0);
-    LRU_CONV(0);
-    LRU_LOAD(1);
-    __syncthreads();
-    for (int ti = 0; ti < 64; ++ti) {
-      if (ti + 1 < 64) {
-        LRU_CONV((ti + 1) & 1);
-        if (ti + 2 < 64) LRU_LOAD(ti + 2);
-      }
-      __syncthreads();
-    }
-#undef LRU_LOAD
-#undef LRU_CONV
-  } else {
-    bf16x8 Br[4], Bi[4];
-    const int chl = half * 64 + 16 * w + c, ch = blk * 128 + chl;
+  const int cgp = w & 3, th = w >> 2;
+  bf16x8 Br[4], Bi[4];
+  const int chl = half * 64 + 16 * cgp + c, ch = blk * 128 + chl;
+  {
     const u16* wrg = (const u16*)(p.ws + WS_WSM + (size_t)layer * WSM_STRIDE + 24 * MiB);
     const u16* wr_ = wrg + ((size_t)((dir * 2 + 0) * 16 + blk)) * 16384 + chl * 128;
     const u16* wi_ = wrg + ((size_t)((dir * 2 + 1) * 16 + blk)) * 16384 + chl * 128;
@@ -763,87 +808,112 @@
       Br[kk] = *(const bf16x8*)(wr_ + kk * 32 + q * 8);
       Bi[kk] = *(const bf16x8*)(wi_ + kk * 32 + q * 8);
     }
-    const float br = p.b_rg[((layer * 2 + dir) * 2 + 0) * DM + ch];
-    const float bi = p.b_rg[((layer * 2 + dir) * 2 + 1) * DM + ch];
-    const float lam = p.lam[(layer * 2 + dir) * DM + ch];
-    const float sp8 = -8.f * (fmaxf(-lam, 0.f) + log1pf(__expf(-fabsf(lam))));
-    float carry = 0.f;
+  }
+  const float br = p.b_rg[((layer * 2 + dir) * 2 + 0) * DM + ch];
+  const float bi = p.b_rg[((layer * 2 + dir) * 2 + 1) * DM + ch];
+  const float lam = p.lam[(layer * 2 + dir) * DM + ch];
+  const float sp8 = -8.f * (fmaxf(-lam, 0.f) + log1pf(__expf(-fabsf(lam))));
+  float carry = 0.f;
+  __syncthreads();
+  LRU_LOAD(0);
+  LRU_CONV(0);
+  LRU_LOAD(1);
+  __syncthreads();
+  for (int ti = 0; ti < 64; ++ti) {
+    if (ti + 1 < 64) {
+      LRU_CONV((ti + 1) & 1);
+      if (ti + 2 < 64) LRU_LOAD(ti + 2);
+    }
+    const int tile = dir ? 63 - ti : ti, s0 = tile * 64;
+    const u16* xcb = (const u16*)(lds + (ti & 1) * 17408);
+    const float* xcf = (const float*)(lds + 34816 + (ti & 1) * 17408);
+    float* xo = xchg + (ti & 1) * 256;
+    f32x4 ar[2], ai_[2];
+#pragma unroll
+    for (int mm = 0; mm < 2; ++mm) {
+      const int m = 2 * th + mm;
+      ar[mm] = f32x4{0.f, 0.f, 0.f, 0.f};
+      ai_[mm] = f32x4{0.f, 0.f, 0.f, 0.f};
+#pragma unroll
+      for (int kk = 0; kk < 4; ++kk) {
+        bf16x8 af = *(const bf16x8*)(xcb + (16 * m + c) * 136 + kk * 32 + q * 8);
+        ar[mm] = MFMA16(af, Br[kk], ar[mm]);
+        ai_[mm] = MFMA16(af, Bi[kk], ai_[mm]);
+      }
+    }
+    float Hh[2][4], Pp[2][4];
+    float cH = 0.f, cP = 1.f;
+#pragma unroll
+    for (int mi = 0; mi < 2; ++mi) {
+      const int mm = dir ? 1 - mi : mi, m = 2 * th + mm;
+      float a_[4], u_[4];
+#pragma unroll
+      for (int i = 0; i < 4; ++i) {
+        float rg = sigmoidf_(ar[mm][i] + br), ig = sigmoidf_(ai_[mm][i] + bi);
+        float a = __expf(sp8 * rg);
+        float xv = xcf[(16 * m + 4 * q + i) * 68 + 16 * cgp + c];
+        a_[i] = a;
+        u_[i] = __builtin_amdgcn_sqrtf(fmaxf(1.f - a * a, 0.f)) * ig * xv;
+      }
+      float A4 = a_[0] * a_[1] * a_[2] * a_[3];
+      float hin = cH, pin = cP;
+      if (!dir) {
+        float U4 = ((u_[0] * a_[1] + u_[1]) * a_[2] + u_[2]) * a_[3] + u_[3];
+#pragma unroll
+        for (int qq = 0; qq < 3; ++qq) {
+          float Aq = __shfl(A4, qq * 16 + c), Uq = __shfl(U4, qq * 16 + c);
+          if (qq < q) { hin = Aq * hin + Uq; pin = Aq * pin; }
+        }
+        Hh[mm][0] = a_[0] * hin + u_[0];       Pp[mm][0] = a_[0] * pin;
+        Hh[mm][1] = a_[1] * Hh[mm][0] + u_[1]; Pp[mm][1] = a_[1] * Pp[mm][0];
+        Hh[mm][2] = a_[2] * Hh[mm][1] + u_[2]; Pp[mm][2] = a_[2] * Pp[mm][1];
+        Hh[mm][3] = a_[3] * Hh[mm][2] + u_[3]; Pp[mm][3] = a_[3] * Pp[mm][2];
+        cH = __shfl(Hh[mm][3], 48 + c);
+        cP = __shfl(Pp[mm][3], 48 + c);
+      } else {
+        float U4 = ((u_[3] * a_[2] + u_[2]) * a_[1] + u_[1]) * a_[0] + u_[0];
+#pragma unroll
+        for (int qq = 3; qq > 0; --qq) {
+          float Aq = __shfl(A4, qq * 16 + c), Uq = __shfl(U4, qq * 16 + c);
+          if (qq > q) { hin = Aq * hin + Uq; pin = Aq * pin; }
+        }
+        Hh[mm][3] = a_[3] * hin + u_[3];       Pp[mm][3] = a_[3] * pin;
+        Hh[mm][2] = a_[2] * Hh[mm][3] + u_[2]; Pp[mm][2] = a_[2] * Pp[mm][3];
+        Hh[mm][1] = a_[1] * Hh[mm][2] + u_[1]; Pp[mm][1] = a_[1] * Pp[mm][2];
+        Hh[mm][0] = a_[0] * Hh[mm][1] + u_[0]; Pp[mm][0] = a_[0] * Pp[mm][1];
+        cH = __shfl(Hh[mm][0], c);
+        cP = __shfl(Pp[mm][0], c);
+      }
+    }
+    if (q == 0) { xo[(th * 64 + 16 * cgp + c) * 2] = cP; xo[(th * 64 + 16 * cgp + c) * 2 + 1] = cH; }
     __syncthreads();
-    for (int ti = 0; ti < 64; ++ti) {
-      const int tile = dir ? 63 - ti : ti, s0 = tile * 64;
-      const u16* xcb = (const u16*)(lds + (ti & 1) * 17408);
-      const float* xcf = (const float*)(lds + 34816 + (ti & 1) * 17408);
-      f32x4 ar[4], ai_[4];
-#pragma unroll
-      for (int m = 0; m < 4; ++m) {
-        ar[m] = f32x4{0.f, 0.f, 0.f, 0.f};
-        ai_[m] = f32x4{0.f, 0.f, 0.f, 0.f};
-#pragma unroll
-        for (int kk = 0; kk < 4; ++kk) {
-          bf16x8 af = *(const bf16x8*)(xcb + (16 * m + c) * 136 + kk * 32 + q * 8);
-          ar[m] = MFMA16(af, Br[kk], ar[m]);
-          ai_[m] = MFMA16(af, Bi[kk], ai_[m]);
-        }
-      }
-#pragma unroll
-      for (int mi = 0; mi < 4; ++mi) {
-        const int m = dir ? 3 - mi : mi;
-        float a_[4], u_[4];
-#pragma unroll
-        for (int i = 0; i < 4; ++i) {
-          float rg = sigmoidf_(ar[m][i] + br), ig = sigmoidf_(ai_[m][i] + bi);
-          float a = __expf(sp8 * rg);
-          float xv = xcf[(16 * m + 4 * q + i) * 68 + 16 * w + c];
-          a_[i] = a;
-          u_[i] = sqrtf(fmaxf(1.f - a * a, 0.f)) * ig * xv;
-        }
-        float A4 = a_[0] * a_[1] * a_[2] * a_[3];
-        float hv[4];
-        if (!dir) {
-          float U4 = ((u_[0] * a_[1] + u_[1]) * a_[2] + u_[2]) * a_[3] + u_[3];
-          float hin = carry;
-#pragma unroll
-          for (int qq = 0; qq < 3; ++qq) {
-            float Aq = __shfl(A4, qq * 16 + c), Uq = __shfl(U4, qq * 16 + c);
-            if (qq < q) hin = Aq * hin + Uq;
-          }
-          hv[0] = a_[0] * hin + u_[0];
-          hv[1] = a_[1] * hv[0] + u_[1];
-          hv[2] = a_[2] * hv[1] + u_[2];
-          hv[3] = a_[3] * hv[2] + u_[3];
-          carry = __shfl(hv[3], 48 + c);
-        } else {
-          float U4 = ((u_[3] * a_[2] + u_[2]) * a_[1] + u_[1]) * a_[0] + u_[0];
-          float hin = carry;
-#pragma unroll
-          for (int qq = 3; qq > 0; --qq) {
-            float Aq = __shfl(A4, qq * 16 + c), Uq = __shfl(U4, qq * 16 + c);
-            if (qq > q) hin = Aq * hin + Uq;
-          }
-          hv[3] = a_[3] * hin + u_[3];
-          hv[2] = a_[2] * hv[3] + u_[2];
-          hv[1] = a_[1] * hv[2] + u_[1];
-          hv[0] = a_[0] * hv[1] + u_[0];
-          carry = __shfl(hv[0], c);
-        }
+    {
+      const float oP = xo[((1 - th) * 64 + 16 * cgp + c) * 2], oH = xo[((1 - th) * 64 + 16 * cgp + c) * 2 + 1];
+      const bool first = dir ? (th == 1) : (th == 0);
+      const float cin = first ? carry : (oP * carry + oH);
+      carry = first ? (oP * (cP * carry + cH) + oH) : (cP * (oP * carry + oH) + cH);
+#pragma unroll
+      for (int mm = 0; mm < 2; ++mm)
 #pragma unroll
         for (int i = 0; i < 4; ++i)
-          hdst[((size_t)b * SEQ + s0 + 16 * m + 4 * q + i) * DM + ch] = f2bf(hv[i]);
-      }
-      __syncthreads();
+          hdst[((size_t)b * SEQ + s0 + 16 * (2 * th + mm) + 4 * q + i) * DM + ch] = f2bf(Hh[mm][i] + Pp[mm][i] * cin);
     }
   }
   __syncthreads();
+#undef LRU_LOAD
+#undef LRU_CONV
 }
 
 __device__ __forceinline__ void phase_mixers(const Params& p, int layer, char* lds, int wave) {
-  for (int it = blockIdx.x; it < 512; it += gridDim.x) {
-    if (it < 256) {
+  const int n_ml = (PROBE_DUP == 2 && layer == 0) ? 2 : 1, n_lr = (PROBE_DUP == 3 && layer == 0) ? 2 : 1;
+  for (int it = blockIdx.x; it < 256; it += gridDim.x) {
+    for (int rep = 0; rep < n_ml; ++rep) {
       int j = it >> 3;
       mlstm_item(p, layer, (it & 7) * 4 + (j >> 3), j & 7, lds, wave);
-    } else {
-      if (((it - 256) >> 1) & 1) lru_item<1>(p, layer, it - 256, lds, wave);
-      else lru_item<0>(p, layer, it - 256, lds, wave);
+    }
+    for (int rep = 0; rep < n_lr; ++rep) {
+      if ((it >> 1) & 1) lru_item<1>(p, layer, it, lds, wave);
+      else lru_item<0>(p, layer, it, lds, wave);
     }
   }
 }
@@ -899,25 +969,90 @@
   }
 }
 
+#define XB_TMO      128
+#define XB_XCNT(j)  (256  + 64 * (j))
+#define XB_XSUB(j)  (1280 + 64 * (j))
+#define XB_XGEN(j)  (2304 + 64 * (j))
+#define XB_TOP      3328
+#define XB_TOPGEN   3392
+#define XCD_BAR_WORDS 3456
+#define XB_SPIN_CAP (1u << 22)
+__device__ __forceinline__ unsigned xb_ld(unsigned* p) { return __hip_atomic_load(p, __ATOMIC_RELAXED, __HIP_MEMORY_SCOPE_AGENT); }
+__device__ __forceinline__ unsigned xb_add(unsigned* p, unsigned v) { return __hip_atomic_fetch_add(p, v, __ATOMIC_RELAXED, __HIP_MEMORY_SCOPE_AGENT); }
+__device__ __forceinline__ unsigned xb_xcc_id() { return (unsigned)__builtin_amdgcn_s_getreg((3 << 11) | 20) & 0xFu; }
+#define XB_SPIN(cond, bar) do { unsigned _sp = 0; while (cond) { __builtin_amdgcn_s_sleep(1); \
+    if ((++_sp & 255u) == 0u) { if (xb_ld(&(bar)[XB_TMO])) break; if (_sp > XB_SPIN_CAP) { atomicAdd(&(bar)[XB_TMO], 1u); break; } } } } while (0)
+__device__ __forceinline__ void xcd_barrier_complete(unsigned* bar, unsigned x, unsigned& nloc, unsigned& nx) {
+  const unsigned G = gridDim.x;
+  unsigned sum, cnt, mine, sp = 0u;
+  for (;;) {
+    sum = 0u; cnt = 0u; mine = 0u;
+#pragma unroll
+    for (unsigned j = 0; j < 16; ++j) { const unsigned c = xb_ld(&bar[XB_XCNT(j)]); sum += c; cnt += (c > 0u) ? 1u : 0u; mine = (j == x) ? c : mine; }
+    if (sum == G) break;
+    __builtin_amdgcn_s_sleep(1);
+    if ((++sp & 255u) == 0u) { if (xb_ld(&bar[XB_TMO])) break; if (sp > XB_SPIN_CAP) { atomicAdd(&bar[XB_TMO], 1u); break; } }
+  }
+  nloc = mine > 0u ? mine : 1u; nx = cnt > 0u ? cnt : 1u;
+}
+__device__ __forceinline__ void xcd_barrier(unsigned* bar, unsigned x, volatile LAS unsigned* st, int wave) {
+  asm volatile("s_waitcnt vmcnt(0)" ::: "memory");
+  __syncthreads();
+  if (wave == 0 && fresh_lane() == 0) {
+    __builtin_amdgcn_s_waitcnt(0);
+    unsigned nloc = st[0], nx = st[1];
+    if (nloc == 0u) { xcd_barrier_complete(bar, x, nloc, nx); st[0] = nloc; st[1] = nx; }
+    const unsigned old = xb_add(&bar[XB_XSUB(x)], 1u);
+    const unsigned gen = old / nloc;
+    if (old + 1u == (gen + 1u) * nloc) {
+      __builtin_amdgcn_fence(__ATOMIC_RELEASE, "agent");
+      asm volatile("s_waitcnt vmcnt(0)" ::: "memory");
+      const unsigned og = xb_add(&bar[XB_TOP], 1u);
+      const unsigned tg = og / nx;
+      if (og + 1u == (tg + 1u) * nx) xb_add(&bar[XB_TOPGEN], 1u);
+      else XB_SPIN(xb_ld(&bar[XB_TOPGEN]) == tg, bar);
+      __builtin_amdgcn_fence(__ATOMIC_ACQUIRE, "agent");
+      xb_add(&bar[XB_XGEN(x)], 1u);
+      asm volatile("s_waitcnt vmcnt(0)" ::: "memory");
+    } else {
+      XB_SPIN(xb_ld(&bar[XB_XGEN(x)]) == gen, bar);
+      __builtin_amdgcn_fence(__ATOMIC_ACQUIRE, "agent");
+      asm volatile("s_waitcnt vmcnt(0)" ::: "memory");
+    }
+  }
+  __syncthreads();
+}
+
 constexpr int NPHASE = 13;
-#define PH(n, code)                         \
-  if (ph_lo <= (n) && (n) < ph_hi) {        \
-    if ((n) > ph_lo) cg::this_grid().sync(); \
-    code;                                   \
+#ifndef XBAR
+#define XBAR 1
+#endif
+#define PH(n, code)                                                            \
+  if (ph_lo <= (n) && (n) < ph_hi) {                                           \
+    if ((n) > ph_lo) {                                                         \
+      if (XBAR && (n) > 1) xcd_barrier(xbar, xcc, xst, wave);                  \
+      else cg::this_grid().sync();                                             \
+    }                                                                          \
+    code;                                                                      \
   }
 __global__ void __launch_bounds__(512, 2) mega(Params p, int ph_lo, int ph_hi) {
   extern __shared__ __attribute__((aligned(16))) char lds[];
   const int wave = __builtin_amdgcn_readfirstlane(threadIdx.x >> 6);
-  PH(0, { phase_convert(p, lds, wave); if (PROBE_DUP == 5) phase_convert(p, lds, wave); phase_rowpass(p, 0, p.x, wave); })
+  unsigned* xbar = (unsigned*)(p.ws + WS_BAR);
+  volatile LAS unsigned* xst = (volatile LAS unsigned*)((LAS unsigned char*)lds + (LDS_BYTES - 16));
+  const unsigned xcc = xb_xcc_id();
+  if (XBAR) {
+    if (threadIdx.x == 0) { xst[0] = 0u; xst[1] = 0u; (void)xb_add(&xbar[XB_XCNT(xcc)], 1u); }
+    __syncthreads();
+  }
+  PH(0, { phase_convert(p, lds, wave); if (PROBE_DUP == 5) phase_convert(p, lds, wave); phase_rowpass<true>(p, 0, p.x, lds, wave); })
   PH(1, { phase_inproj(p, 0, lds, wave); if (PROBE_DUP == 1) { __syncthreads(); phase_inproj(p, 0, lds, wave); } })
-  PH(2, { phase_mixers(p, 0, lds, wave);
-          if (PROBE_DUP == 2) { int j = blockIdx.x >> 3; mlstm_item(p, 0, (blockIdx.x & 7) * 4 + (j >> 3), j & 7, lds, wave); }
-          if (PROBE_DUP == 3) { if ((blockIdx.x >> 1) & 1) lru_item<1>(p, 0, blockIdx.x, lds, wave); else lru_item<0>(p, 0, blockIdx.x, lds, wave); } })
+  PH(2, phase_mixers(p, 0, lds, wave))
   PH(3, { if (PROBE_DUP == 8) phase_post<true>(p, 0, wave); phase_post(p, 0, wave); })
   PH(4, { phase_branch(p, 0, lds, wave); if (PROBE_DUP == 4) { __syncthreads(); phase_branch(p, 0, lds, wave); } })
   PH(5, phase_outproj(p, 0, lds, wave))
-  PH(6, { phase_rowpass(p, 1, p.out, wave);
-          if (PROBE_DUP == 6) phase_rowpass(p, 1, p.out, wave);
+  PH(6, { phase_rowpass<false>(p, 1, p.out, lds, wave);
+          if (PROBE_DUP == 6) phase_rowpass<false>(p, 1, p.out, lds, wave);
           if (PROBE_DUP == 7) { for (int i = 0; i < 10; ++i) cg::this_grid().sync(); } })
   PH(7, phase_inproj(p, 1, lds, wave))
   PH(8, phase_mixers(p, 1, lds, wave))
@@ -952,6 +1087,7 @@
   p.w_o = (const float*)d_in[12]; p.final_g = (const float*)d_in[13];
   p.out = (float*)d_out; p.ws = (unsigned char*)d_ws;
 #if COOP
+  if (XBAR) (void)hipMemsetAsync((unsigned char*)d_ws + WS_BAR, 0, XCD_BAR_WORDS * 4, stream);
   int lo = 0, hi = NPHASE;
   void* args[] = {&p, &lo, &hi};
   hipError_t e = hipLaunchCooperativeKernel((const void*)mega, dim3(grid), dim3(512), args, LDS_BYTES, stream);
```
